# Performance work log

Measured on AMD Instinct MI355X. Metric: run time of the kernel, lower is better.

Reference implementation:

```python
"""One inference step of a hybrid diffusion / flow-matching backbone (DEPTH layers, shared weights).

Each layer: adaLN modulation (shift/scale/gate from SiLU(cond) @ w_mod), sandwich RMSNorm, a
parallel-branch token mixer (A: GQA with per-head q/k RMSNorm and 2-D axial rotary; B: bidirectional
multi-scale retention, chunkwise-recurrent; C: multi-head latent attention with low-rank KV and a
decoupled 2-D rotary key) fed by ONE combined input projection, branch outputs projected to D_MODEL,
merged by per-channel sigmoid gates, then one output projection; then a squared-ReLU MLP.
Context tokens are an un-noised prefix through the same weights: modulated by c_ctx, they read only
context; latent tokens read latent + all context keys in one softmax, and retention scans over latent
start from the final context states of the same direction.

Inputs:
  x_prompt (BATCH, SEQ, D_MODEL)             context tokens of new requests (group i)
  x_sample (DEC_BATCH, DEC_SEQ, D_MODEL)     noisy latent tokens, 64-wide grid (group ii)
  c        (DEC_BATCH, D_MODEL)              conditioning vectors of group ii
  cache_attn_k / cache_attn_v (DEC_BATCH, DEPTH, PAST_LEN, A_KV_HEADS, HEAD_DIM)
  state_ret_fwd / state_ret_bwd (DEC_BATCH, DEPTH, B_HEADS, B_QK_DIM, B_V_DIM)
  cache_mla_ckv   (DEC_BATCH, DEPTH, PAST_LEN, C_KV_RANK)
  cache_mla_krope (DEC_BATCH, DEPTH, PAST_LEN, C_ROPE_DIM)
  c_ctx (D_MODEL,) learned context modulation vector; then per-layer weights stacked on a DEPTH axis.
Output tuple:
  (y_prompt (BATCH, SEQ, D_MODEL), y_sample (DEC_BATCH, DEC_SEQ, D_MODEL),
   new_attn_k (BATCH, DEPTH, SEQ, A_KV_HEADS, HEAD_DIM), new_attn_v (same),
   new_ret_fwd (BATCH, DEPTH, B_HEADS, B_QK_DIM, B_V_DIM), new_ret_bwd (same),
   new_mla_ckv (BATCH, DEPTH, SEQ, C_KV_RANK), new_mla_krope (BATCH, DEPTH, SEQ, C_ROPE_DIM))
"""
import jax, jax.numpy as jnp
from jax import lax

D_MODEL = 2048
BATCH = 16
SEQ = 256
DEPTH = 4
DEC_BATCH = 2
DEC_SEQ = 4096
PAST_LEN = 512

GRID_W = 64
HEAD_DIM = 128
ROPE_THETA = 10000.0
EPS = 1e-6
Q_BLOCK = 128
A_HEADS = 8
A_KV_HEADS = 2
B_HEADS = 4
B_QK_DIM = 128
B_V_DIM = 256
B_CHUNK = 128
C_HEADS = 8
C_Q_RANK = 512
C_KV_RANK = 256
C_NOPE_DIM = 128
C_ROPE_DIM = 64
C_V_DIM = 128
D_FF = 4 * D_MODEL
N_BRANCH = 3
A_Q_W = A_HEADS * HEAD_DIM
A_KV_W = A_KV_HEADS * HEAD_DIM
B_QK_W = B_HEADS * B_QK_DIM
B_V_W = B_HEADS * B_V_DIM
GATE_W = N_BRANCH * D_MODEL
IN_WIDTH = A_Q_W + 2 * A_KV_W + 2 * B_QK_W + 2 * B_V_W + C_Q_RANK + C_KV_RANK + C_ROPE_DIM + GATE_W


def rms_norm(x, g):
    xf = x.astype(jnp.float32)
    y = xf * lax.rsqrt(jnp.mean(xf * xf, axis=-1, keepdims=True) + EPS)
    return (y * g.astype(jnp.float32)).astype(x.dtype)


def grid_positions(n_tokens):
    rows = n_tokens // GRID_W
    row = jnp.repeat(jnp.arange(rows, dtype=jnp.int32), GRID_W)
    col = jnp.tile(jnp.arange(GRID_W, dtype=jnp.int32), rows)
    return row, col


def rope_1d(x, pos):
    half = x.shape[-1] // 2
    inv = ROPE_THETA ** (-jnp.arange(half, dtype=jnp.float32) / half)
    ang = pos.astype(jnp.float32)[:, None] * inv[None, :]
    cos = jnp.cos(ang)[None, :, None, :]
    sin = jnp.sin(ang)[None, :, None, :]
    x1 = x[..., :half].astype(jnp.float32)
    x2 = x[..., half:].astype(jnp.float32)
    return jnp.concatenate([x1 * cos - x2 * sin, x2 * cos + x1 * sin], axis=-1).astype(x.dtype)


def rope_2d(x, row, col):
    h = x.shape[-1] // 2
    return jnp.concatenate([rope_1d(x[..., :h], row), rope_1d(x[..., h:], col)], axis=-1)


def block_attention(q, k, v, scale):
    b, nq, hq, dq = q.shape
    g = k.shape[2]
    rep = hq // g
    nblk = nq // Q_BLOCK
    qb = q.reshape(b, nblk, Q_BLOCK, g, rep, dq).transpose(1, 0, 2, 3, 4, 5)

    def one_block(qblk):
        s = jnp.einsum('bqgrd,bkgd->bgrqk', qblk, k, preferred_element_type=jnp.float32) * scale
        p = jax.nn.softmax(s, axis=-1).astype(v.dtype)
        return jnp.einsum('bgrqk,bkge->bqgre', p, v)

    o = lax.map(one_block, qb)
    return o.transpose(1, 0, 2, 3, 4, 5).reshape(b, nq, hq, v.shape[-1])


def retention_scan(q, k, v, log_gamma, s0):
    b, n, h, dk = q.shape
    dv = v.shape[-1]
    nc = n // B_CHUNK
    qc = q.reshape(b, nc, B_CHUNK, h, dk).astype(jnp.float32)
    kc = k.reshape(b, nc, B_CHUNK, h, dk).astype(jnp.float32) * (dk ** -0.5)
    vc = v.reshape(b, nc, B_CHUNK, h, dv).astype(jnp.float32)
    lg = log_gamma.astype(jnp.float32)
    idx = jnp.arange(B_CHUNK, dtype=jnp.float32)
    diff = idx[:, None] - idx[None, :]
    decay_in = jnp.where(diff[None] >= 0, jnp.exp(jnp.maximum(diff, 0.0)[None] * lg[:, None, None]), 0.0)
    q_decay = jnp.exp((idx + 1.0)[None, :] * lg[:, None])
    k_decay = jnp.exp((B_CHUNK - 1.0 - idx)[None, :] * lg[:, None])
    chunk_decay = jnp.exp(B_CHUNK * lg)
    scores = jnp.einsum('bnihd,bnjhd->bnhij', qc, kc) * decay_in
    o_inner = jnp.einsum('bnhij,bnjhe->bnihe', scores, vc)
    kv = jnp.einsum('bnjhd,hj,bnjhe->bnhde', kc, k_decay, vc)

    def step(s, kv_n):
        return chunk_decay[None, :, None, None] * s + kv_n, s

    s_final, s_prev = lax.scan(step, s0.astype(jnp.float32), jnp.moveaxis(kv, 1, 0))
    s_prev = jnp.moveaxis(s_prev, 0, 1)
    o_cross = jnp.einsum('bnihd,bnhde->bnihe', qc, s_prev) * q_decay.T[None, None, :, :, None]
    o = (o_inner + o_cross).reshape(b, n, h, dv).astype(v.dtype)
    return o, s_final


def bidir_retention(q, k, v, lg_f, lg_b, s0_f, s0_b):
    o_f, s_f = retention_scan(q, k, v, lg_f, s0_f)
    o_b, s_b = retention_scan(q[:, ::-1], k[:, ::-1], v[:, ::-1], lg_b, s0_b)
    return o_f + o_b[:, ::-1], s_f, s_b


def mixer(h, p, pos, ctx):
    b, n, _ = h.shape
    widths = [A_Q_W, A_KV_W, A_KV_W, B_QK_W, B_QK_W, B_V_W, B_V_W, C_Q_RANK, C_KV_RANK, C_ROPE_DIM]
    offsets = []
    acc = 0
    for w in widths:
        acc += w
        offsets.append(acc)
    proj = h @ p['w_in']
    a_q, a_k, a_v, b_q, b_k, b_v, b_g, c_ql, c_kvl, c_kr, gates = jnp.split(proj, offsets, axis=-1)

    a_q = rms_norm(a_q.reshape(b, n, A_HEADS, HEAD_DIM), p['attn_q_norm'])
    a_k = rms_norm(a_k.reshape(b, n, A_KV_HEADS, HEAD_DIM), p['attn_k_norm'])
    a_v = a_v.reshape(b, n, A_KV_HEADS, HEAD_DIM)
    b_q = b_q.reshape(b, n, B_HEADS, B_QK_DIM)
    b_k = b_k.reshape(b, n, B_HEADS, B_QK_DIM)
    b_v = b_v.reshape(b, n, B_HEADS, B_V_DIM)
    lg_f = jax.nn.log_sigmoid(p['ret_decay_fwd'].astype(jnp.float32))
    lg_b = jax.nn.log_sigmoid(p['ret_decay_bwd'].astype(jnp.float32))
    cq = rms_norm(c_ql, p['mla_q_norm']) @ p['w_mla_uq']
    cq = cq.reshape(b, n, C_HEADS, C_NOPE_DIM + C_ROPE_DIM)
    q_nope, q_rope = cq[..., :C_NOPE_DIM], cq[..., C_NOPE_DIM:]
    ckv = rms_norm(c_kvl, p['mla_kv_norm'])
    krope = c_kr

    if pos is None:
        keys_a, vals_a = a_k, a_v
        s0_f = jnp.zeros((b, B_HEADS, B_QK_DIM, B_V_DIM), jnp.float32)
        s0_b = s0_f
        ckv_all, krope_all = ckv, krope
    else:
        row, col = pos
        ctx_k, ctx_v, s0_f, s0_b, ctx_ckv, ctx_krope = ctx
        a_q = rope_2d(a_q, row, col)
        keys_a = jnp.concatenate([rope_2d(a_k, row, col), ctx_k.astype(a_k.dtype)], axis=1)
        vals_a = jnp.concatenate([a_v, ctx_v.astype(a_v.dtype)], axis=1)
        b_q = rope_2d(b_q, row, col)
        b_k = rope_2d(b_k, row, col)
        q_rope = rope_2d(q_rope, row, col)
        krope_lat = rope_2d(krope[:, :, None, :], row, col)[:, :, 0, :]
        ckv_all = jnp.concatenate([ckv, ctx_ckv.astype(ckv.dtype)], axis=1)
        krope_all = jnp.concatenate([krope_lat, ctx_krope.astype(krope.dtype)], axis=1)

    o_a = block_attention(a_q, keys_a, vals_a, HEAD_DIM ** -0.5).reshape(b, n, A_Q_W)

    o_b, s_f, s_b = bidir_retention(b_q, b_k, b_v, lg_f, lg_b, s0_f, s0_b)
    o_b = rms_norm(o_b, p['ret_gn'].reshape(B_HEADS, B_V_DIM)).reshape(b, n, B_V_W)
    o_b = jax.nn.silu(b_g) * o_b

    nk = ckv_all.shape[1]
    kv_up = (ckv_all @ p['w_mla_ukv']).reshape(b, nk, C_HEADS, C_NOPE_DIM + C_V_DIM)
    k_nope, v_c = kv_up[..., :C_NOPE_DIM], kv_up[..., C_NOPE_DIM:]
    k_c = jnp.concatenate([k_nope, jnp.broadcast_to(krope_all[:, :, None, :], (b, nk, C_HEADS, C_ROPE_DIM))], axis=-1)
    q_c = jnp.concatenate([q_nope, q_rope], axis=-1)
    o_c = block_attention(q_c, k_c, v_c, (C_NOPE_DIM + C_ROPE_DIM) ** -0.5).reshape(b, n, C_HEADS * C_V_DIM)

    g = jax.nn.sigmoid(gates.reshape(b, n, N_BRANCH, D_MODEL))
    merged = (g[:, :, 0] * (o_a @ p['w_branch_a'])
              + g[:, :, 1] * (o_b @ p['w_branch_b'])
              + g[:, :, 2] * (o_c @ p['w_branch_c']))
    out = merged @ p['w_out']
    if pos is None:
        return out, (a_k, a_v, s_f, s_b, ckv, krope)
    return out, None


def layer(x, mod, p, pos, ctx):
    shift1, scale1, gate1, shift2, scale2, gate2 = jnp.split(mod[:, None, :].astype(x.dtype), 6, axis=-1)
    h = rms_norm(x, p['g_pre_mix']) * (1.0 + scale1) + shift1
    m, new_ctx = mixer(h, p, pos, ctx)
    x = x + gate1 * rms_norm(m, p['g_post_mix'])
    h = rms_norm(x, p['g_pre_mlp']) * (1.0 + scale2) + shift2
    f = jnp.square(jax.nn.relu(h @ p['w_mlp_up'])) @ p['w_mlp_down']
    x = x + gate2 * rms_norm(f, p['g_post_mlp'])
    return x, new_ctx


def _normal(k, shape, scale):
    return jax.random.normal(k, shape, jnp.float32) * scale


def setup_inputs(seed: int = 0) -> dict:
    key = jax.random.key(seed)
    ks = jax.random.split(key, 40)
    D = D_MODEL
    base_decay = jnp.log(2.0 ** (5.0 + jnp.arange(B_HEADS, dtype=jnp.float32)) - 1.0)
    return {
        'x_prompt': _normal(ks[0], (BATCH, SEQ, D), 1.0),
        'x_sample': _normal(ks[1], (DEC_BATCH, DEC_SEQ, D), 1.0),
        'c': _normal(ks[2], (DEC_BATCH, D), 1.0),
        'cache_attn_k': _normal(ks[3], (DEC_BATCH, DEPTH, PAST_LEN, A_KV_HEADS, HEAD_DIM), 1.0),
        'cache_attn_v': _normal(ks[4], (DEC_BATCH, DEPTH, PAST_LEN, A_KV_HEADS, HEAD_DIM), 1.0),
        'state_ret_fwd': _normal(ks[5], (DEC_BATCH, DEPTH, B_HEADS, B_QK_DIM, B_V_DIM), 0.3),
        'state_ret_bwd': _normal(ks[6], (DEC_BATCH, DEPTH, B_HEADS, B_QK_DIM, B_V_DIM), 0.3),
        'cache_mla_ckv': _normal(ks[7], (DEC_BATCH, DEPTH, PAST_LEN, C_KV_RANK), 1.0),
        'cache_mla_krope': _normal(ks[8], (DEC_BATCH, DEPTH, PAST_LEN, C_ROPE_DIM), 1.0),
        'c_ctx': _normal(ks[9], (D,), 1.0),
        'w_mod': _normal(ks[10], (DEPTH, D, 6 * D), 0.5 * D ** -0.5),
        'b_mod': _normal(ks[11], (DEPTH, 6 * D), 0.02),
        'g_pre_mix': 1.0 + _normal(ks[12], (DEPTH, D), 0.02),
        'g_post_mix': 1.0 + _normal(ks[13], (DEPTH, D), 0.02),
        'g_pre_mlp': 1.0 + _normal(ks[14], (DEPTH, D), 0.02),
        'g_post_mlp': 1.0 + _normal(ks[15], (DEPTH, D), 0.02),
        'w_in': _normal(ks[16], (DEPTH, D, IN_WIDTH), D ** -0.5),
        'attn_q_norm': 1.0 + _normal(ks[17], (DEPTH, HEAD_DIM), 0.02),
        'attn_k_norm': 1.0 + _normal(ks[18], (DEPTH, HEAD_DIM), 0.02),
        'ret_decay_fwd': base_decay[None, :] + _normal(ks[19], (DEPTH, B_HEADS), 0.1),
        'ret_decay_bwd': base_decay[None, :] + _normal(ks[20], (DEPTH, B_HEADS), 0.1),
        'ret_gn': 1.0 + _normal(ks[21], (DEPTH, B_V_W), 0.02),
        'mla_q_norm': 1.0 + _normal(ks[22], (DEPTH, C_Q_RANK), 0.02),
        'mla_kv_norm': 1.0 + _normal(ks[23], (DEPTH, C_KV_RANK), 0.02),
        'w_mla_uq': _normal(ks[24], (DEPTH, C_Q_RANK, C_HEADS * (C_NOPE_DIM + C_ROPE_DIM)), C_Q_RANK ** -0.5),
        'w_mla_ukv': _normal(ks[25], (DEPTH, C_KV_RANK, C_HEADS * (C_NOPE_DIM + C_V_DIM)), C_KV_RANK ** -0.5),
        'w_branch_a': _normal(ks[26], (DEPTH, A_Q_W, D), A_Q_W ** -0.5),
        'w_branch_b': _normal(ks[27], (DEPTH, B_V_W, D), B_V_W ** -0.5),
        'w_branch_c': _normal(ks[28], (DEPTH, C_HEADS * C_V_DIM, D), (C_HEADS * C_V_DIM) ** -0.5),
        'w_out': _normal(ks[29], (DEPTH, D, D), D ** -0.5),
        'w_mlp_up': _normal(ks[30], (DEPTH, D, D_FF), D ** -0.5),
        'w_mlp_down': _normal(ks[31], (DEPTH, D_FF, D), D_FF ** -0.5),
    }


def reference(x_prompt, x_sample, c, cache_attn_k, cache_attn_v, state_ret_fwd, state_ret_bwd,
              cache_mla_ckv, cache_mla_krope, c_ctx, w_mod, b_mod, g_pre_mix, g_post_mix,
              g_pre_mlp, g_post_mlp, w_in, attn_q_norm, attn_k_norm, ret_decay_fwd, ret_decay_bwd,
              ret_gn, mla_q_norm, mla_kv_norm, w_mla_uq, w_mla_ukv, w_branch_a, w_branch_b,
              w_branch_c, w_out, w_mlp_up, w_mlp_down):
    row, col = grid_positions(x_sample.shape[1])
    y_p = x_prompt
    y_s = x_sample
    ak_l, av_l, sf_l, sb_l, ckv_l, kr_l = [], [], [], [], [], []
    for l in range(DEPTH):
        p = {
            'g_pre_mix': g_pre_mix[l], 'g_post_mix': g_post_mix[l],
            'g_pre_mlp': g_pre_mlp[l], 'g_post_mlp': g_post_mlp[l],
            'w_in': w_in[l], 'attn_q_norm': attn_q_norm[l], 'attn_k_norm': attn_k_norm[l],
            'ret_decay_fwd': ret_decay_fwd[l], 'ret_decay_bwd': ret_decay_bwd[l], 'ret_gn': ret_gn[l],
            'mla_q_norm': mla_q_norm[l], 'mla_kv_norm': mla_kv_norm[l],
            'w_mla_uq': w_mla_uq[l], 'w_mla_ukv': w_mla_ukv[l],
            'w_branch_a': w_branch_a[l], 'w_branch_b': w_branch_b[l], 'w_branch_c': w_branch_c[l],
            'w_out': w_out[l], 'w_mlp_up': w_mlp_up[l], 'w_mlp_down': w_mlp_down[l],
        }
        mod_ctx = (jax.nn.silu(c_ctx) @ w_mod[l] + b_mod[l])[None, :]
        y_p, (ak, av, sf, sb, ckv, kr) = layer(y_p, mod_ctx, p, None, None)
        ak_l.append(ak); av_l.append(av); sf_l.append(sf); sb_l.append(sb); ckv_l.append(ckv); kr_l.append(kr)
        mod_lat = jax.nn.silu(c) @ w_mod[l] + b_mod[l]
        ctx = (cache_attn_k[:, l], cache_attn_v[:, l], state_ret_fwd[:, l], state_ret_bwd[:, l],
               cache_mla_ckv[:, l], cache_mla_krope[:, l])
        y_s, _ = layer(y_s, mod_lat, p, (row, col), ctx)
    new_attn_k = jnp.stack(ak_l, axis=1)
    new_attn_v = jnp.stack(av_l, axis=1)
    new_ret_fwd = jnp.stack(sf_l, axis=1)
    new_ret_bwd = jnp.stack(sb_l, axis=1)
    new_mla_ckv = jnp.stack(ckv_l, axis=1)
    new_mla_krope = jnp.stack(kr_l, axis=1)
    return (y_p, y_s, new_attn_k, new_attn_v, new_ret_fwd, new_ret_bwd, new_mla_ckv, new_mla_krope)
```

## Files before the change

kernel.hip:

```cpp
#include <hip/hip_runtime.h>
#include <cstdio>
#include <cstdint>

#define LAS __attribute__((address_space(3)))
#define GAS __attribute__((address_space(1)))
typedef unsigned short bf16_t;
typedef short bf16x8 __attribute__((ext_vector_type(8)));
typedef short s16x4 __attribute__((ext_vector_type(4)));
typedef float f32x4 __attribute__((ext_vector_type(4)));
typedef float f32x2 __attribute__((ext_vector_type(2)));
typedef float f32x16 __attribute__((ext_vector_type(16)));
typedef unsigned u32x4 __attribute__((ext_vector_type(4)));
typedef unsigned u32x2 __attribute__((ext_vector_type(2)));

constexpr int DM = 2048, NCTX = 4096, NLAT = 8192, NTOK = 12288, DEPTH = 4, DFF = 8192;
constexpr int NPROJ = 11776;
constexpr int C_AQ = 0, C_AK = 1024, C_AV = 1280, C_BQ = 1536, C_BK = 2048, C_BV = 2560, C_BG = 3584, C_CQL = 4608, C_CKV = 5120, C_CKR = 5376, C_GATE = 5632;
constexpr int NALL = 13312;
constexpr int KVL = 4608;
constexpr float EPS = 1e-6f;
constexpr int NWAVES = 8, NTHR = 512;

constexpr size_t WS_CTL = 0, CTL_BYTES = 1u << 20;
constexpr size_t WS_MOD = CTL_BYTES;
constexpr size_t WS_WIN = 2u << 20;
constexpr size_t SZ_WIN = (size_t)NPROJ * DM * 2;
constexpr size_t WS_WUQ = WS_WIN + 4 * SZ_WIN;
constexpr size_t SZ_WUQ = (size_t)1536 * 512 * 2;
constexpr size_t WS_WUKV = WS_WUQ + 4 * SZ_WUQ;
constexpr size_t SZ_WUKV = (size_t)2048 * 256 * 2;
constexpr size_t WS_WBR = WS_WUKV + 4 * SZ_WUKV;
constexpr size_t SZ_WBR1 = (size_t)2048 * 1024 * 2;
constexpr size_t WS_WOUT = WS_WBR + 12 * SZ_WBR1;
constexpr size_t SZ_WOUT = (size_t)2048 * 2048 * 2;
constexpr size_t WS_WUP = WS_WOUT + 4 * SZ_WOUT;
constexpr size_t SZ_WUP = (size_t)8192 * 2048 * 2;
constexpr size_t WS_WDN = WS_WUP + 4 * SZ_WUP;
constexpr size_t WS_H = WS_WDN + 4 * SZ_WUP;
constexpr size_t WS_PROJ = WS_H + (size_t)NTOK * DM * 2;
constexpr size_t WS_KA = WS_PROJ + (size_t)NTOK * NPROJ * 2;
constexpr size_t WS_VA = WS_KA + (size_t)NALL * 256 * 2;
constexpr size_t WS_CKV = WS_VA + (size_t)NALL * 256 * 2;
constexpr size_t WS_KROPE = WS_CKV + (size_t)NALL * 256 * 2;
constexpr size_t WS_CQ = WS_KROPE + (size_t)NALL * 64 * 2;
constexpr size_t WS_KVUP = WS_CQ + (size_t)NTOK * 1536 * 2;
constexpr size_t WS_OABC = WS_KVUP + (size_t)NALL * 2048 * 2;
constexpr size_t SZ_O1 = (size_t)NTOK * 1024 * 2;
constexpr size_t WS_MERGED = WS_OABC + 3 * SZ_O1;
constexpr size_t WS_PART = WS_MERGED + (size_t)NTOK * DM * 2;
constexpr size_t SZ_PART1 = (size_t)NTOK * DM * 4;
constexpr size_t WS_END = WS_PART + 2 * SZ_PART1;
constexpr size_t RET_ST = 32768;
constexpr size_t WS_RKV = WS_PART;
constexpr size_t WS_RS = WS_PART + (size_t)96 * 4 * 2 * RET_ST * 4;
static_assert(WS_RS + (size_t)96 * 4 * 2 * RET_ST * 2 <= WS_END, "ws map");

constexpr int LDS_BYTES = 147456;
constexpr int LDSCTL_OFF = 131072;
constexpr int LDS_RS_OFF = 131072 + 1024;

__device__ __forceinline__ unsigned cvt_pk_bf16(float lo, float hi) { unsigned r; asm volatile("v_cvt_pk_bf16_f32 %0, %1, %2" : "=v"(r) : "v"(lo), "v"(hi)); return r; }
__device__ __forceinline__ float bf_lo(unsigned u) { return __uint_as_float(u << 16); }
__device__ __forceinline__ float bf_hi(unsigned u) { return __uint_as_float(u & 0xffff0000u); }
template <int X> __device__ __forceinline__ float swz_xor(float v) { return __int_as_float(__builtin_amdgcn_ds_swizzle(__float_as_int(v), 0x1f | (X << 10))); }
__device__ __forceinline__ float wave_sum(float v) {
    v += swz_xor<1>(v); v += swz_xor<2>(v); v += swz_xor<4>(v); v += swz_xor<8>(v); v += swz_xor<16>(v);
    auto rr = __builtin_amdgcn_permlane32_swap(__float_as_uint(v), __float_as_uint(v), false, false);
    return __uint_as_float(rr[0]) + __uint_as_float(rr[1]);
}
__device__ __forceinline__ float fast_exp(float x) { return __builtin_amdgcn_exp2f(x * 1.4426950408889634f); }
__device__ __forceinline__ float sigmoidf_(float x) { return __builtin_amdgcn_rcpf(1.0f + fast_exp(-x)); }
__device__ __forceinline__ float siluf_(float x) { return x * sigmoidf_(x); }
#define LDS_WAIT() asm volatile("s_waitcnt lgkmcnt(0)" ::: "memory")
#define VM_WAIT() asm volatile("s_waitcnt vmcnt(0)" ::: "memory")

#define XB_TMO      128
#define XB_XCNT(j)  (256  + 64 * (j))
#define XB_XSUB(j)  (1280 + 64 * (j))
#define XB_XGEN(j)  (2304 + 64 * (j))
#define XB_TOP      3328
#define XB_TOPGEN   3392
#define XCD_BAR_WORDS 3456
#define XB_SPIN_CAP (1u << 22)
__device__ __forceinline__ unsigned xb_ld(unsigned* p)              { return __hip_atomic_load(p, __ATOMIC_RELAXED, __HIP_MEMORY_SCOPE_AGENT); }
__device__ __forceinline__ unsigned xb_add(unsigned* p, unsigned v) { return __hip_atomic_fetch_add(p, v, __ATOMIC_RELAXED, __HIP_MEMORY_SCOPE_AGENT); }
__device__ __forceinline__ unsigned xb_xcc_id() { return (unsigned)__builtin_amdgcn_s_getreg((3 << 11) | 20) & 0xFu; }
#define XB_SPIN(cond, bar) do { unsigned _sp = 0; while (cond) { __builtin_amdgcn_s_sleep(1); \
    if ((++_sp & 255u) == 0u) { if (xb_ld(&(bar)[XB_TMO])) break; if (_sp > XB_SPIN_CAP) { atomicAdd(&(bar)[XB_TMO], 1u); break; } } } } while (0)
struct XcdBarrier { unsigned* bar; unsigned x; volatile LAS unsigned* st; };
__device__ __forceinline__ XcdBarrier xcd_barrier_post(unsigned* bar, volatile LAS unsigned* st) {
    XcdBarrier b; b.bar = bar; b.x = xb_xcc_id(); b.st = st;
    if (threadIdx.x == 0) (void)xb_add(&bar[XB_XCNT(b.x)], 1u);
    return b;
}
__device__ __forceinline__ void xcd_barrier_complete(unsigned* bar, unsigned x, unsigned& nloc, unsigned& nx) {
    const unsigned G = gridDim.x * gridDim.y * gridDim.z;
    unsigned sum, cnt, mine, sp = 0u;
    for (;;) {
        sum = 0u; cnt = 0u; mine = 0u;
#pragma unroll
        for (unsigned j = 0; j < 16; ++j) { const unsigned c = xb_ld(&bar[XB_XCNT(j)]); sum += c; cnt += (c > 0u) ? 1u : 0u; mine = (j == x) ? c : mine; }
        if (sum == G) break;
        __builtin_amdgcn_s_sleep(1);
        if ((++sp & 255u) == 0u) { if (xb_ld(&bar[XB_TMO])) break; if (sp > XB_SPIN_CAP) { atomicAdd(&bar[XB_TMO], 1u); break; } }
    }
    nloc = mine > 0u ? mine : 1u; nx = cnt > 0u ? cnt : 1u;
}
__device__ __forceinline__ void xcd_barrier(const XcdBarrier& b, const bool leader) {
    asm volatile("s_waitcnt vmcnt(0)" ::: "memory");
    __syncthreads();
    if (leader) {
        unsigned* bar = b.bar;
        __builtin_amdgcn_s_waitcnt(0);
        unsigned nloc = b.st[0], nx = b.st[1];
        if (nloc == 0u) { xcd_barrier_complete(bar, b.x, nloc, nx); b.st[0] = nloc; b.st[1] = nx; }
        const unsigned old = xb_add(&bar[XB_XSUB(b.x)], 1u);
        const unsigned gen = old / nloc;
        if (old + 1u == (gen + 1u) * nloc) {
            __builtin_amdgcn_fence(__ATOMIC_RELEASE, "agent");
            asm volatile("s_waitcnt vmcnt(0)" ::: "memory");
            const unsigned og = xb_add(&bar[XB_TOP], 1u);
            const unsigned tg = og / nx;
            if (og + 1u == (tg + 1u) * nx) xb_add(&bar[XB_TOPGEN], 1u);
            else XB_SPIN(xb_ld(&bar[XB_TOPGEN]) == tg, bar);
            __builtin_amdgcn_fence(__ATOMIC_ACQUIRE, "agent");
            xb_add(&bar[XB_XGEN(b.x)], 1u);
            asm volatile("s_waitcnt vmcnt(0)" ::: "memory");
        } else {
            XB_SPIN(xb_ld(&bar[XB_XGEN(b.x)]) == gen, bar);
            __builtin_amdgcn_fence(__ATOMIC_ACQUIRE, "agent");
            asm volatile("s_waitcnt vmcnt(0)" ::: "memory");
        }
    }
    __syncthreads();
}

namespace pg8 {
constexpr int BM = 256, BK = 64, HALF = 128, HTB = HALF * BK * 2, STAGE_BYTES = 8 * HTB, NXCD = 8, WGM = 8;
__host__ __device__ __forceinline__ int lds_byte(int r, int c) { const int st = (r >> 4) * 2 + (c >> 5), rr = r & 15, cc = c & 31, ob = rr * 64 + cc * 2; return st * 1024 + (ob ^ (((ob >> 9) & 1) << 5)); }
__host__ __device__ __forceinline__ void stage_rc(int b, int& R, int& C) { const int st = b / 1024, sb = b % 1024, swz = sb ^ (((sb >> 9) & 1) << 5); R = (st >> 1) * 16 + swz / 64; C = (st & 1) * 32 + (swz % 64) / 2; }
__host__ __device__ __forceinline__ int perm32(int rho) { const int n = rho >> 4, i = rho & 15; return 8 * (i >> 2) + 4 * n + (i & 3); }

struct Unit { int pm, pn, z; };
template <int M, int N, int NZ, bool ZINNER>
__device__ __forceinline__ bool next_unit(int k, int G, int c, Unit& u) {
    constexpr int nM = M / BM, nN = N / BM, nNx = ZINNER ? nN : nN * NZ, nwg = nM * nNx;
    int i, z;
    if (ZINNER) { i = k / NZ; z = k - i * NZ; } else { i = k; z = 0; }
    const int L = i * G + c; if (L >= nwg) return false;
    int wgid = L; { constexpr int q = nwg / NXCD, r = nwg % NXCD; const int xcd = wgid % NXCD, off = wgid / NXCD; wgid = (xcd < r ? xcd * (q + 1) : r * (q + 1) + (xcd - r) * q) + off; }
    constexpr int nig = WGM * nNx; const int gid = wgid / nig, fm = gid * WGM, gsz = (nM - fm) < WGM ? (nM - fm) : WGM;
    u.pm = fm + ((wgid % nig) % gsz); const int pnx = (wgid % nig) / gsz;
    if (ZINNER) { u.pn = pnx; u.z = z; } else { u.z = pnx / nN; u.pn = pnx - u.z * nN; }
    return true;
}

template <int ACT  > struct EpiBf16 {
    static constexpr bool PERM = true;
    bf16_t* O; int ldc; size_t zstride;
    __device__ __forceinline__ void operator()(const f32x4 (&acc)[2][2][4][2], const Unit& u, int wr, int wc, int fr, int fq) const {
        const int row0 = u.pm * BM + wr * 64 + fr; const int col0 = u.pn * BM + wc * 32 + 8 * fq; bf16_t* Oz = O + (size_t)u.z * zstride;
#pragma unroll
        for (int ai = 0; ai < 2; ++ai)
#pragma unroll
            for (int m = 0; m < 4; ++m) { bf16_t* rowp = Oz + (size_t)(row0 + ai * HALF + m * 16) * ldc + col0;
#pragma unroll
                for (int bj = 0; bj < 2; ++bj) { f32x4 v0 = acc[ai][bj][m][0], v1 = acc[ai][bj][m][1];
                    if (ACT == 1) {
#pragma unroll
                        for (int j = 0; j < 4; ++j) { const float a = fmaxf(v0[j], 0.f), b = fmaxf(v1[j], 0.f); v0[j] = a * a; v1[j] = b * b; } }
                    u32x4 w; w.x = cvt_pk_bf16(v0[0], v0[1]); w.y = cvt_pk_bf16(v0[2], v0[3]); w.z = cvt_pk_bf16(v1[0], v1[1]); w.w = cvt_pk_bf16(v1[2], v1[3]);
                    *(u32x4*)(rowp + bj * HALF) = w; } }
    }
};
struct EpiF32Z {
    static constexpr bool PERM = false;
    float* C; int ldc; size_t zstride;
    __device__ __forceinline__ void operator()(const f32x4 (&acc)[2][2][4][2], const Unit& u, int wr, int wc, int fr, int fq) const {
        const int row0 = u.pm * BM + wr * 64 + fr, col0 = u.pn * BM + wc * 32 + 4 * fq; float* Cz = C + (size_t)u.z * zstride;
#pragma unroll
        for (int ai = 0; ai < 2; ++ai)
#pragma unroll
            for (int m = 0; m < 4; ++m) { float* rowp = Cz + (size_t)(row0 + ai * HALF + m * 16) * ldc + col0;
#pragma unroll
                for (int bj = 0; bj < 2; ++bj)
#pragma unroll
                    for (int n = 0; n < 2; ++n) *(f32x4*)(rowp + bj * HALF + n * 16) = acc[ai][bj][m][n]; }
    }
};
struct EpiBranch {
    static constexpr bool PERM = true;
    const bf16_t* gates; int ldg;
    float* scr; bf16_t* O;
    __device__ __forceinline__ void operator()(const f32x4 (&acc)[2][2][4][2], const Unit& u, int wr, int wc, int fr, int fq) const {
        const int row0 = u.pm * BM + wr * 64 + fr; const int col0 = u.pn * BM + wc * 32 + 8 * fq;
#pragma unroll
        for (int ai = 0; ai < 2; ++ai)
#pragma unroll
            for (int m = 0; m < 4; ++m) { const size_t row = (size_t)(row0 + ai * HALF + m * 16);
#pragma unroll
                for (int bj = 0; bj < 2; ++bj) { const int col = col0 + bj * HALF;
                    const u32x4 g = *(const u32x4*)(gates + row * ldg + (size_t)u.z * 2048 + col);
                    f32x4 v0 = acc[ai][bj][m][0], v1 = acc[ai][bj][m][1];
                    v0[0] *= sigmoidf_(bf_lo(g.x)); v0[1] *= sigmoidf_(bf_hi(g.x)); v0[2] *= sigmoidf_(bf_lo(g.y)); v0[3] *= sigmoidf_(bf_hi(g.y));
                    v1[0] *= sigmoidf_(bf_lo(g.z)); v1[1] *= sigmoidf_(bf_hi(g.z)); v1[2] *= sigmoidf_(bf_lo(g.w)); v1[3] *= sigmoidf_(bf_hi(g.w));
                    float* sp = scr + row * 2048 + col;
                    if (u.z != 0) { v0 += *(const f32x4*)sp; v1 += *(const f32x4*)(sp + 4); }
                    if (u.z != 2) { *(f32x4*)sp = v0; *(f32x4*)(sp + 4) = v1; }
                    else { u32x4 w; w.x = cvt_pk_bf16(v0[0], v0[1]); w.y = cvt_pk_bf16(v0[2], v0[3]); w.z = cvt_pk_bf16(v1[0], v1[1]); w.w = cvt_pk_bf16(v1[2], v1[3]);
                        *(u32x4*)(O + row * 2048 + col) = w; } } }
    }
};

template <class Epi, int M, int N, int LDA, int LDB, int KU, int NZ, bool ZINNER, size_t AZS, size_t BZS, bool ALIGN_EPI = true>
__device__ __forceinline__ void gemm_phase(LAS unsigned char* lds, const int tid, const void* Aptr, const void* Bptr, int G, int c, const Epi& E) {
    const char* const Abase = (const char*)Aptr; const char* const Bbase = (const char*)Bptr;
    const int wid = __builtin_amdgcn_readfirstlane(tid >> 6), lane = tid & 63, wr = wid >> 2, wc = wid & 3, fr = lane & 15, fq = lane >> 4;
    constexpr int nt = KU / BK;
    unsigned voffA[2], voffB[2];
#pragma unroll
    for (int i = 0; i < 2; ++i) { int R, C; stage_rc(tid * 16 + i * 8192, R, C); const int Rb = Epi::PERM ? ((R & ~31) + perm32(R & 31)) : R;
        voffA[i] = (unsigned)(R * LDA + C) * 2u; voffB[i] = (unsigned)(Rb * LDB + C) * 2u; }
    constexpr size_t kstep = (size_t)(BK * 2);
    constexpr size_t hstepA = (size_t)HALF * LDA * 2, hstepB = (size_t)HALF * LDB * 2;
    constexpr size_t tstepA = 2 * hstepA, tstepB = 2 * hstepB;
    const unsigned ldsw = (unsigned)wid * 1024u;
    const int aoff = lds_byte(wr * 64 + fr, fq * 8), boff = lds_byte(wc * 32 + fr, fq * 8);
#define PG8_SA(b, h) (((b) * 2 + (h)) * HTB)
#define PG8_SB(b, h) ((4 + (b) * 2 + (h)) * HTB)
#define PG8_STAGE(bufoff, gbase, voff) do { _Pragma("unroll") for (int _i = 0; _i < 2; ++_i) \
        __builtin_amdgcn_global_load_lds((const unsigned*)((const char*)(gbase) + (voff)[_i]), (LAS unsigned*)(lds + (bufoff) + ldsw + _i * 8192), 16, 0, 0); } while (0)
#define PG8_LDA(dst, b, h) do { _Pragma("unroll") for (int m = 0; m < 4; ++m) _Pragma("unroll") for (int k = 0; k < 2; ++k) dst[m][k] = *(const LAS bf16x8*)(lds + PG8_SA(b, h) + aoff + m * 2048 + k * 1024); } while (0)
#define PG8_LDB(dst, b, h) do { _Pragma("unroll") for (int n = 0; n < 2; ++n) _Pragma("unroll") for (int k = 0; k < 2; ++k) dst[n][k] = *(const LAS bf16x8*)(lds + PG8_SB(b, h) + boff + n * 2048 + k * 1024); } while (0)
#define PG8_MMA(ai, bj, At, Bt) do { __builtin_amdgcn_s_setprio(1); _Pragma("unroll") for (int m = 0; m < 4; ++m) _Pragma("unroll") for (int n = 0; n < 2; ++n) _Pragma("unroll") for (int k = 0; k < 2; ++k) \
        acc[ai][bj][m][n] = __builtin_amdgcn_mfma_f32_16x16x32_bf16(Bt[n][k], At[m][k], acc[ai][bj][m][n], 0, 0, 0); __builtin_amdgcn_s_setprio(0); } while (0)
#define PG8_WAIT_V(n) asm volatile("s_waitcnt vmcnt(" #n ")" ::: "memory")
#define PG8_WAIT_L(n) asm volatile("s_waitcnt lgkmcnt(" #n ")" ::: "memory")
#define PG8_BAR __builtin_amdgcn_s_barrier()
#define PG8_SCHED __builtin_amdgcn_sched_barrier(0)
    Unit cur, nxt; int ui = 0;
    if (!next_unit<M, N, NZ, ZINNER>(0, G, c, cur)) return;
    f32x4 acc[2][2][4][2];
#pragma unroll
    for (int a = 0; a < 2; ++a)
#pragma unroll
        for (int b = 0; b < 2; ++b)
#pragma unroll
            for (int m = 0; m < 4; ++m)
#pragma unroll
                for (int n = 0; n < 2; ++n) acc[a][b][m][n] = (f32x4){0.f, 0.f, 0.f, 0.f};
    bf16x8 At[4][2], B0[2][2], B1[2][2];
    const char* cA = Abase + (size_t)cur.z * AZS + (size_t)cur.pm * tstepA; const char* cB = Bbase + (size_t)cur.z * BZS + (size_t)cur.pn * tstepB;
    PG8_STAGE(PG8_SB(0, 0), cB, voffB); PG8_STAGE(PG8_SB(0, 1), cB + hstepB, voffB); PG8_STAGE(PG8_SA(0, 0), cA, voffA); PG8_STAGE(PG8_SA(0, 1), cA + hstepA, voffA);
    if (wr == 1) PG8_BAR;
    PG8_WAIT_V(2); PG8_BAR;
    PG8_STAGE(PG8_SB(1, 0), cB + kstep, voffB); PG8_STAGE(PG8_SA(1, 0), cA + kstep, voffA); PG8_STAGE(PG8_SB(1, 1), cB + hstepB + kstep, voffB);
    PG8_WAIT_V(6); PG8_BAR;
    for (;;) {
        const bool has_next = next_unit<M, N, NZ, ZINNER>(ui + 1, G, c, nxt);
        const char* nA = has_next ? Abase + (size_t)nxt.z * AZS + (size_t)nxt.pm * tstepA : cA; const char* nB = has_next ? Bbase + (size_t)nxt.z * BZS + (size_t)nxt.pn * tstepB : cB;
#pragma nounroll
        for (int t = 0; t < nt; t += 2) {
            const bool last = (t == nt - 2);
            const char* a1 = cA + (size_t)(t + 1) * kstep;
            const char* a2 = last ? nA : cA + (size_t)(t + 2) * kstep; const char* b2 = last ? nB : cB + (size_t)(t + 2) * kstep;
            const char* a3 = a2 + kstep; const char* b3 = b2 + kstep;
            PG8_LDB(B0, 0, 0); PG8_LDB(B1, 0, 1); PG8_SCHED; PG8_LDA(At, 0, 0); PG8_STAGE(PG8_SA(1, 1), a1 + hstepA, voffA);
            PG8_WAIT_V(8); PG8_WAIT_L(0); PG8_BAR; PG8_MMA(0, 0, At, B0); PG8_MMA(0, 1, At, B1); PG8_BAR; PG8_SCHED;
            PG8_LDA(At, 0, 1); PG8_STAGE(PG8_SB(0, 0), b2, voffB); PG8_STAGE(PG8_SB(0, 1), b2 + hstepB, voffB); PG8_STAGE(PG8_SA(0, 0), a2, voffA);
            PG8_WAIT_V(8); PG8_WAIT_L(0); PG8_BAR; PG8_MMA(1, 0, At, B0); PG8_MMA(1, 1, At, B1); PG8_BAR; PG8_SCHED;
            PG8_LDB(B0, 1, 0); PG8_LDB(B1, 1, 1); PG8_SCHED; PG8_LDA(At, 1, 0); PG8_STAGE(PG8_SA(0, 1), a2 + hstepA, voffA);
            PG8_WAIT_V(8); PG8_WAIT_L(0); PG8_BAR; PG8_MMA(0, 0, At, B0); PG8_MMA(0, 1, At, B1); PG8_BAR; PG8_SCHED;
            PG8_LDA(At, 1, 1); PG8_STAGE(PG8_SB(1, 0), b3, voffB); PG8_STAGE(PG8_SB(1, 1), b3 + hstepB, voffB); PG8_STAGE(PG8_SA(1, 0), a3, voffA);
            PG8_WAIT_V(8); PG8_WAIT_L(0); PG8_BAR; PG8_MMA(1, 0, At, B0); PG8_MMA(1, 1, At, B1); PG8_BAR; PG8_SCHED;
        }
        if constexpr (ALIGN_EPI) { if (wr == 0) PG8_BAR; }
        E(acc, cur, wr, wc, fr, fq);
        if (!has_next) break;
#pragma unroll
        for (int a = 0; a < 2; ++a)
#pragma unroll
            for (int b = 0; b < 2; ++b)
#pragma unroll
                for (int m = 0; m < 4; ++m)
#pragma unroll
                    for (int n = 0; n < 2; ++n) acc[a][b][m][n] = (f32x4){0.f, 0.f, 0.f, 0.f};
        cur = nxt; cA = nA; cB = nB; ++ui;
        if constexpr (ALIGN_EPI) { if (wr == 1) PG8_BAR; }
    }
    PG8_WAIT_V(0);
    if constexpr (!ALIGN_EPI) { if (wr == 0) PG8_BAR; }
    PG8_BAR;
#undef PG8_SA
#undef PG8_SB
#undef PG8_STAGE
#undef PG8_LDA
#undef PG8_LDB
#undef PG8_MMA
#undef PG8_WAIT_V
#undef PG8_WAIT_L
#undef PG8_BAR
#undef PG8_SCHED
}
}

namespace att {
constexpr int NW = 8, QBLK = 32, KVBLK = 64;
constexpr int SHM_T = KVBLK * 128 * 2;
#define KSWZ(row, colB) ((row) * 256 + ((colB) ^ (((row) & 7) << 4)))
#define SBAR() __builtin_amdgcn_sched_barrier(0)
__device__ __forceinline__ int crow(int r, int hi) { return (r & 3) + 8 * (r >> 2) + 4 * hi; }
__device__ __forceinline__ int v_st(int k, int c) { const int kk = (k & ~0xC) | ((k & 4) << 1) | ((k & 8) >> 1); return ((kk >> 3) * 4 + (c >> 5)) * 512 + ((kk & 7) * 32 + (c & 31)) * 2; }
__device__ __forceinline__ int v_rd_base(int lane) { return ((lane & 3) << 3) | (((lane >> 2) & 3) << 6) | (((lane >> 4) & 1) << 5) | (((lane >> 5) & 1) << 8); }
constexpr int v_rd_off(int d0, int ks, int half) { return d0 * 512 + ks * 4096 + half * 2048; }
template <int OFF> __device__ __forceinline__ s16x4 tr_read(int vb) {
    s16x4 r; asm volatile("ds_read_b64_tr_b16 %0, %1 offset:%2" : "=&v"(r) : "v"(vb), "i"(OFF) : "memory"); return r;
}
#define PKLH(L, H) (bf16x8){L[0], L[1], L[2], L[3], H[0], H[1], H[2], H[3]}
template <int D0> __device__ __forceinline__ void pv_one(f32x16& od, int vb, bf16x8 pa0, bf16x8 pa1, bf16x8 pa2, bf16x8 pa3) {
    const s16x4 l0 = tr_read<v_rd_off(D0, 0, 0)>(vb), h0 = tr_read<v_rd_off(D0, 0, 1)>(vb), l1 = tr_read<v_rd_off(D0, 1, 0)>(vb), h1 = tr_read<v_rd_off(D0, 1, 1)>(vb);
    const s16x4 l2 = tr_read<v_rd_off(D0, 2, 0)>(vb), h2 = tr_read<v_rd_off(D0, 2, 1)>(vb), l3 = tr_read<v_rd_off(D0, 3, 0)>(vb), h3 = tr_read<v_rd_off(D0, 3, 1)>(vb);
    asm volatile("s_waitcnt lgkmcnt(0)" ::: "memory"); SBAR();
    od = __builtin_amdgcn_mfma_f32_32x32x16_bf16(pa0, PKLH(l0, h0), od, 0, 0, 0);
    od = __builtin_amdgcn_mfma_f32_32x32x16_bf16(pa1, PKLH(l1, h1), od, 0, 0, 0);
    od = __builtin_amdgcn_mfma_f32_32x32x16_bf16(pa2, PKLH(l2, h2), od, 0, 0, 0);
    od = __builtin_amdgcn_mfma_f32_32x32x16_bf16(pa3, PKLH(l3, h3), od, 0, 0, 0);
}
__device__ __forceinline__ void pv_d0(f32x16* o, int vb, bf16x8 pa0, bf16x8 pa1, bf16x8 pa2, bf16x8 pa3) {
    pv_one<0>(o[0], vb, pa0, pa1, pa2, pa3); pv_one<1>(o[1], vb, pa0, pa1, pa2, pa3); pv_one<2>(o[2], vb, pa0, pa1, pa2, pa3); pv_one<3>(o[3], vb, pa0, pa1, pa2, pa3);
}
__device__ __forceinline__ void p_to_frags(const f32x16& p0, const f32x16& p1, bf16x8& pa0, bf16x8& pa1, bf16x8& pa2, bf16x8& pa3) {
#define PK4(P, BASE, OUT) do { unsigned a0 = cvt_pk_bf16(P[BASE + 0], P[BASE + 1]), a1 = cvt_pk_bf16(P[BASE + 2], P[BASE + 3]);   \
    unsigned b0 = cvt_pk_bf16(P[BASE + 4], P[BASE + 5]), b1 = cvt_pk_bf16(P[BASE + 6], P[BASE + 7]);                              \
    auto r0 = __builtin_amdgcn_permlane32_swap(a0, b0, false, false); auto r1 = __builtin_amdgcn_permlane32_swap(a1, b1, false, false); \
    u32x4 w = {r0[0], r1[0], r0[1], r1[1]}; OUT = *reinterpret_cast<bf16x8*>(&w); } while (0)
    PK4(p0, 0, pa0); PK4(p0, 8, pa1); PK4(p1, 0, pa2); PK4(p1, 8, pa3);
#undef PK4
}
template <int DQK> struct Cfg { static constexpr float SCALE = DQK == 128 ? 0.088388347648318440f : 0.072168783648703220f; static constexpr float THR = 8.f; };
template <int DQK>
__device__ __forceinline__ void partialSM(f32x16& p0, f32x16& p1, float& m_reg, float& mn, float& alpha) {
    constexpr float SCALE = Cfg<DQK>::SCALE, THR = Cfg<DQK>::THR;
    constexpr float C = SCALE * 1.4426950408889634f;
    float pmax = p0[0];
#pragma unroll
    for (int r = 1; r < 16; ++r) pmax = fmaxf(pmax, p0[r]);
#pragma unroll
    for (int r = 0; r < 16; ++r) pmax = fmaxf(pmax, p1[r]);
    { auto rr = __builtin_amdgcn_permlane32_swap(__float_as_uint(pmax), __float_as_uint(pmax), false, false);
      pmax = fmaxf(__uint_as_float(rr[0]), __uint_as_float(rr[1])); }
    if (__builtin_expect(__all(pmax - m_reg <= THR / SCALE), 1)) { mn = m_reg; alpha = 1.f; }
    else { mn = fmaxf(m_reg, pmax); alpha = __builtin_amdgcn_exp2f((m_reg - mn) * C); m_reg = mn; }
    float mnC = -mn * C;
#pragma unroll
    for (int r = 0; r < 16; ++r) p0[r] = fmaf(p0[r], C, mnC);
#pragma unroll
    for (int r = 0; r < 16; ++r) p1[r] = fmaf(p1[r], C, mnC);
#pragma unroll
    for (int r = 0; r < 16; ++r) p0[r] = __builtin_amdgcn_exp2f(p0[r]);
}
__device__ __forceinline__ void finishSM(f32x16& p0, f32x16& p1, float alpha, float& l_reg, bf16x8& pa0, bf16x8& pa1, bf16x8& pa2, bf16x8& pa3) {
#pragma unroll
    for (int r = 0; r < 16; ++r) p1[r] = __builtin_amdgcn_exp2f(p1[r]);
    float ps = 0;
#pragma unroll
    for (int r = 0; r < 16; ++r) ps += p0[r];
#pragma unroll
    for (int r = 0; r < 16; ++r) ps += p1[r];
    { auto rr = __builtin_amdgcn_permlane32_swap(__float_as_uint(ps), __float_as_uint(ps), false, false);
      ps = __uint_as_float(rr[0]) + __uint_as_float(rr[1]); }
    l_reg = l_reg * alpha + ps;
    p_to_frags(p0, p1, pa0, pa1, pa2, pa3);
}
template <int DQK>
__device__ __forceinline__ void qkt(f32x16& p0, f32x16& p1, const LAS char* Ks, const LAS char* Rs, const bf16x8* qr, int r32, int hi) {
    p0 = f32x16{}; p1 = f32x16{};
#pragma unroll
    for (int d0 = 0; d0 < 8; ++d0) { const int cb = (d0 * 16 + hi * 8) * 2;
        const bf16x8 b0 = *reinterpret_cast<const LAS bf16x8*>(Ks + KSWZ(r32, cb));
        const bf16x8 b1 = *reinterpret_cast<const LAS bf16x8*>(Ks + KSWZ(32 + r32, cb));
        p0 = __builtin_amdgcn_mfma_f32_32x32x16_bf16(b0, qr[d0], p0, 0, 0, 0);
        p1 = __builtin_amdgcn_mfma_f32_32x32x16_bf16(b1, qr[d0], p1, 0, 0, 0); }
    if constexpr (DQK == 192) {
#pragma unroll
        for (int d0 = 0; d0 < 4; ++d0) { const int cb = (d0 * 16 + hi * 8) * 2;
            const bf16x8 b0 = *reinterpret_cast<const LAS bf16x8*>(Rs + KSWZ(r32, cb));
            const bf16x8 b1 = *reinterpret_cast<const LAS bf16x8*>(Rs + KSWZ(32 + r32, cb));
            p0 = __builtin_amdgcn_mfma_f32_32x32x16_bf16(b0, qr[8 + d0], p0, 0, 0, 0);
            p1 = __builtin_amdgcn_mfma_f32_32x32x16_bf16(b1, qr[8 + d0], p1, 0, 0, 0); }
    }
}
template <int DQK> constexpr int attn_lds_bytes() { return 4 * SHM_T + (DQK == 192 ? 2 * SHM_T : 0) + NW * 64 * 4; }

template <int DQK, int LDQ, int LDK, int LDV, int LDO>
__device__ __forceinline__ void attn_body(const bf16_t* __restrict__ Qb, const bf16_t* __restrict__ Kh, const bf16_t* __restrict__ Rh, const bf16_t* __restrict__ Vh,
                                          bf16_t* __restrict__ Ob, int seq, LAS char* lds, const int tid) {
    constexpr int ND = DQK / 16;
    const int wid = tid >> 6, lane = tid & 63, r32 = lane & 31, hi = lane >> 5;
    LAS char* V_lds = lds; LAS char* K_lds = lds + 2 * SHM_T; LAS char* R_lds = lds + 4 * SHM_T;
    LAS float* wsl = (LAS float*)(lds + 4 * SHM_T + (DQK == 192 ? 2 * SHM_T : 0)) + wid * 64; LAS float* li_l = wsl; LAS float* al_l = wsl + 32;
    float m_reg = -1e30f, l_reg = 0; f32x16 o[4] = {}; bf16x8 qr[ND];
    const bf16_t* Qw = Qb + (long)(wid * QBLK + r32) * LDQ + hi * 8;
#pragma unroll
    for (int d0 = 0; d0 < ND; ++d0) qr[d0] = *reinterpret_cast<const bf16x8*>(Qw + d0 * 16);
    const int sr = tid >> 4, sc = (tid & 15) * 8, vst0 = v_st(sr, sc), vst1 = v_st(32 + sr, sc);
    const int rr = tid >> 3, rc = (tid & 7) * 8;
    const int vb0 = (int)(uintptr_t)V_lds + v_rd_base(lane);
    struct { bf16x8 vs0, vs1, ks0, ks1, rs; } sr_[2];
#define SLOAD(i, k0) do { sr_[i].vs0 = *reinterpret_cast<const bf16x8*>(&Vh[(long)((k0) + sr) * LDV + sc]); sr_[i].vs1 = *reinterpret_cast<const bf16x8*>(&Vh[(long)((k0) + 32 + sr) * LDV + sc]); \
    sr_[i].ks0 = *reinterpret_cast<const bf16x8*>(&Kh[(long)((k0) + sr) * LDK + sc]); sr_[i].ks1 = *reinterpret_cast<const bf16x8*>(&Kh[(long)((k0) + 32 + sr) * LDK + sc]); \
    if constexpr (DQK == 192) sr_[i].rs = *reinterpret_cast<const bf16x8*>(&Rh[(long)((k0) + rr) * 64 + rc]); } while (0)
#define SWRITE(b, i) do { *(LAS bf16x8*)(V_lds + (b) * SHM_T + vst0) = sr_[i].vs0; *(LAS bf16x8*)(V_lds + (b) * SHM_T + vst1) = sr_[i].vs1; const int kc = sc * 2; \
    *(LAS bf16x8*)(K_lds + (b) * SHM_T + KSWZ(sr, kc)) = sr_[i].ks0; *(LAS bf16x8*)(K_lds + (b) * SHM_T + KSWZ(32 + sr, kc)) = sr_[i].ks1; \
    if constexpr (DQK == 192) *(LAS bf16x8*)(R_lds + (b) * SHM_T + KSWZ(rr, rc * 2)) = sr_[i].rs; } while (0)
#define SWAIT() do { if constexpr (DQK == 192) asm volatile("s_waitcnt vmcnt(5)" ::: "memory"); else asm volatile("s_waitcnt vmcnt(4)" ::: "memory"); } while (0)
#define RESC(a) do { if (__any((a) < 1.f)) { if (hi == 0) al_l[r32] = (a); asm volatile("s_waitcnt lgkmcnt(0)" ::: "memory"); \
    _Pragma("unroll") for (int d = 0; d < 4; ++d) _Pragma("unroll") for (int r = 0; r < 16; ++r) o[d][r] *= al_l[crow(r, hi)]; } } while (0)
    f32x16 pA0, pA1, pB0, pB1; float mnA, mnB, alA, alB; bf16x8 pa0, pa1, pa2, pa3; const int NT = seq / KVBLK;
    constexpr int SE = 0, SO = 1;
    SLOAD(SE, 0); asm volatile("s_waitcnt vmcnt(0)" ::: "memory"); SWRITE(0, SE); __syncthreads();
    qkt<DQK>(pA0, pA1, K_lds, R_lds, qr, r32, hi); partialSM<DQK>(pA0, pA1, m_reg, mnA, alA);
    SLOAD(SO, KVBLK); if (2 < NT) SLOAD(SE, 2 * KVBLK);
    SWAIT(); SWRITE(1, SO); __syncthreads();
    for (int j = 1; j + 1 < NT; j += 2) {
        SBAR(); qkt<DQK>(pB0, pB1, K_lds + SHM_T, R_lds + SHM_T, qr, r32, hi);
        finishSM(pA0, pA1, alA, l_reg, pa0, pa1, pa2, pa3); SBAR();
        SLOAD(SO, (j + 2) * KVBLK); SBAR();
        pv_d0(o, vb0, pa0, pa1, pa2, pa3); partialSM<DQK>(pB0, pB1, m_reg, mnB, alB);
        __syncthreads(); SWAIT(); SWRITE(0, SE);
        RESC(alB); __syncthreads();
        SBAR(); qkt<DQK>(pA0, pA1, K_lds, R_lds, qr, r32, hi);
        finishSM(pB0, pB1, alB, l_reg, pa0, pa1, pa2, pa3); SBAR();
        if (j + 3 < NT) SLOAD(SE, (j + 3) * KVBLK); SBAR();
        pv_d0(o, vb0 + SHM_T, pa0, pa1, pa2, pa3); partialSM<DQK>(pA0, pA1, m_reg, mnA, alA);
        __syncthreads(); SWAIT(); SWRITE(1, SO);
        RESC(alA); __syncthreads();
    }
    SBAR(); qkt<DQK>(pB0, pB1, K_lds + SHM_T, R_lds + SHM_T, qr, r32, hi);
    finishSM(pA0, pA1, alA, l_reg, pa0, pa1, pa2, pa3); SBAR();
    pv_d0(o, vb0, pa0, pa1, pa2, pa3); partialSM<DQK>(pB0, pB1, m_reg, mnB, alB);
    __syncthreads(); RESC(alB);
    finishSM(pB0, pB1, alB, l_reg, pa0, pa1, pa2, pa3); SBAR();
    pv_d0(o, vb0 + SHM_T, pa0, pa1, pa2, pa3);
    if (hi == 0) li_l[r32] = l_reg; asm volatile("s_waitcnt lgkmcnt(0)" ::: "memory");
    float rli[16];
#pragma unroll
    for (int r = 0; r < 16; ++r) rli[r] = __builtin_amdgcn_rcpf(li_l[crow(r, hi)]);
    bf16_t* Ow = Ob + (long)(wid * QBLK) * LDO;
#pragma unroll
    for (int r = 0; r < 16; ++r) { const int orow = crow(r, hi);
#pragma unroll
        for (int d0 = 0; d0 < 4; ++d0) Ow[(long)orow * LDO + d0 * 32 + r32] = (bf16_t)(cvt_pk_bf16(o[d0][r] * rli[r], 0.f) & 0xffffu); }
    __syncthreads();
#undef SLOAD
#undef SWRITE
#undef SWAIT
#undef RESC
}
template <int DQK, int LDQ, int LDK, int LDV, int LDO>
__device__ __forceinline__ void attn_simple(const bf16_t* __restrict__ Qb, const bf16_t* __restrict__ Kh, const bf16_t* __restrict__ Rh, const bf16_t* __restrict__ Vh,
                                            bf16_t* __restrict__ Ob, int seq, LAS char* lds, const int tid) {
    constexpr int ND = DQK / 16;
    const int wid = tid >> 6, lane = tid & 63, r32 = lane & 31, hi = lane >> 5;
    LAS char* V_lds = lds; LAS char* K_lds = lds + 2 * SHM_T; LAS char* R_lds = lds + 4 * SHM_T;
    LAS float* wsl = (LAS float*)(lds + 4 * SHM_T + (DQK == 192 ? 2 * SHM_T : 0)) + wid * 64; LAS float* li_l = wsl; LAS float* al_l = wsl + 32;
    float m_reg = -1e30f, l_reg = 0; f32x16 o[4] = {}; bf16x8 qr[ND];
    const bf16_t* Qw = Qb + (long)(wid * QBLK + r32) * LDQ + hi * 8;
#pragma unroll
    for (int d0 = 0; d0 < ND; ++d0) qr[d0] = *reinterpret_cast<const bf16x8*>(Qw + d0 * 16);
    const int sr = tid >> 4, sc = (tid & 15) * 8, vst0 = v_st(sr, sc), vst1 = v_st(32 + sr, sc);
    const int rr = tid >> 3, rc = (tid & 7) * 8;
    const int vb0 = (int)(uintptr_t)V_lds + v_rd_base(lane);
    bf16x8 vs0, vs1, ks0, ks1, rs;
#define SLOAD(k0) do { vs0 = *reinterpret_cast<const bf16x8*>(&Vh[(long)((k0) + sr) * LDV + sc]); vs1 = *reinterpret_cast<const bf16x8*>(&Vh[(long)((k0) + 32 + sr) * LDV + sc]); \
    ks0 = *reinterpret_cast<const bf16x8*>(&Kh[(long)((k0) + sr) * LDK + sc]); ks1 = *reinterpret_cast<const bf16x8*>(&Kh[(long)((k0) + 32 + sr) * LDK + sc]); \
    if constexpr (DQK == 192) rs = *reinterpret_cast<const bf16x8*>(&Rh[(long)((k0) + rr) * 64 + rc]); } while (0)
#define SWRITE(b) do { *(LAS bf16x8*)(V_lds + (b) * SHM_T + vst0) = vs0; *(LAS bf16x8*)(V_lds + (b) * SHM_T + vst1) = vs1; const int kc = sc * 2; \
    *(LAS bf16x8*)(K_lds + (b) * SHM_T + KSWZ(sr, kc)) = ks0; *(LAS bf16x8*)(K_lds + (b) * SHM_T + KSWZ(32 + sr, kc)) = ks1; \
    if constexpr (DQK == 192) *(LAS bf16x8*)(R_lds + (b) * SHM_T + KSWZ(rr, rc * 2)) = rs; } while (0)
    const int NT = seq / KVBLK;
    SLOAD(0); asm volatile("s_waitcnt vmcnt(0)" ::: "memory"); SWRITE(0); __syncthreads();
    if (1 < NT) SLOAD(KVBLK);
    for (int j = 0; j < NT; ++j) {
        const int b = j & 1;
        f32x16 p0, p1; float mn, alpha; bf16x8 pa0, pa1, pa2, pa3;
        qkt<DQK>(p0, p1, K_lds + b * SHM_T, R_lds + b * SHM_T, qr, r32, hi);
        partialSM<DQK>(p0, p1, m_reg, mn, alpha);
        if (__any(alpha < 1.f)) { if (hi == 0) al_l[r32] = alpha; asm volatile("s_waitcnt lgkmcnt(0)" ::: "memory");
#pragma unroll
            for (int d = 0; d < 4; ++d)
#pragma unroll
                for (int r = 0; r < 16; ++r) o[d][r] *= al_l[crow(r, hi)]; }
        finishSM(p0, p1, alpha, l_reg, pa0, pa1, pa2, pa3);
        if (j + 1 < NT) SWRITE(b ^ 1);
        if (j + 2 < NT) SLOAD((j + 2) * KVBLK);
        pv_d0(o, vb0 + b * SHM_T, pa0, pa1, pa2, pa3);
        __syncthreads();
    }
    if (hi == 0) li_l[r32] = l_reg; asm volatile("s_waitcnt lgkmcnt(0)" ::: "memory");
    float rli[16];
#pragma unroll
    for (int r = 0; r < 16; ++r) rli[r] = __builtin_amdgcn_rcpf(li_l[crow(r, hi)]);
    bf16_t* Ow = Ob + (long)(wid * QBLK) * LDO;
#pragma unroll
    for (int r = 0; r < 16; ++r) { const int orow = crow(r, hi);
#pragma unroll
        for (int d0 = 0; d0 < 4; ++d0) Ow[(long)orow * LDO + d0 * 32 + r32] = (bf16_t)(cvt_pk_bf16(o[d0][r] * rli[r], 0.f) & 0xffffu); }
    __syncthreads();
#undef SLOAD
#undef SWRITE
}
}

struct Params {
    const float* in[32];
    float* out; unsigned char* ws;
    int ph_lo, ph_hi;
};
enum { I_XP = 0, I_XS, I_C, I_CAK, I_CAV, I_SRF, I_SRB, I_CCKV, I_CKR, I_CCTX, I_WMOD, I_BMOD, I_GPMIX, I_GPOMIX, I_GPMLP, I_GPOMLP, I_WIN, I_AQN, I_AKN, I_RDF, I_RDB, I_RGN,
       I_MQN, I_MKVN, I_WUQ, I_WUKV, I_WBA, I_WBB, I_WBC, I_WOUT, I_WUP, I_WDN };
constexpr size_t O_YP = 0, O_YS = 8388608, O_NAK = 25165824, O_NAV = O_NAK + 4194304, O_NRF = O_NAV + 4194304, O_NRB = O_NRF + 8388608, O_NCKV = O_NRB + 8388608, O_NKR = O_NCKV + 4194304, O_END = O_NKR + 1048576;

typedef const __attribute__((address_space(4))) Params CParams;
struct Ctx {
    LAS unsigned char* lds; int tid, lane, wave, bid, G;
    CParams* p;
};

__device__ __forceinline__ void transpose_item(const float* W, int K, int N, bf16_t* WT, int n_shift_from, int n_shift, LAS float* scr, int item, int lane) {
    const int nblk = N / 32, kb = item / nblk, nb = item - kb * nblk, k0 = 64 * kb, n0 = 32 * nb;
#pragma unroll 8
    for (int i = 0; i < 32; ++i) { const int kk = 2 * i + (lane >> 5); scr[kk * 33 + (lane & 31)] = W[(size_t)(k0 + kk) * N + n0 + (lane & 31)]; }
    LDS_WAIT(); asm volatile("" ::: "memory");
    const int c = lane & 7; const int r0 = n0 + (n0 >= n_shift_from ? n_shift : 0);
#pragma unroll
    for (int j = 0; j < 4; ++j) { const int n = (lane >> 3) + 8 * j; const LAS float* s = scr + (8 * c) * 33 + n;
        u32x4 o; o.x = cvt_pk_bf16(s[0 * 33], s[1 * 33]); o.y = cvt_pk_bf16(s[2 * 33], s[3 * 33]); o.z = cvt_pk_bf16(s[4 * 33], s[5 * 33]); o.w = cvt_pk_bf16(s[6 * 33], s[7 * 33]);
        *(u32x4*)(WT + (size_t)(r0 + n) * K + k0 + 8 * c) = o; }
    LDS_WAIT(); asm volatile("" ::: "memory");
}
__device__ __forceinline__ void phase_prologue(const Ctx& F) {
    CParams& P = *F.p; unsigned char* ws = P.ws;
    {
        LAS float* sv = (LAS float*)F.lds;
        LAS float* red = (LAS float*)(F.lds + 32768);
        for (int i = F.tid; i < 3 * 2048; i += NTHR) { const int v = i >> 11, k = i & 2047; const float x = (v == 0) ? P.in[I_CCTX][k] : P.in[I_C][(v - 1) * 2048 + k]; sv[i] = siluf_(x); }
        __syncthreads();
        float* MOD = (float*)(ws + WS_MOD);
        const int c4 = F.tid & 15, kq = F.tid >> 4;
        for (int it = F.bid; it < 4 * 192; it += F.G) {
            const int l = it / 192, cg = it - l * 192;
            const float* w = P.in[I_WMOD] + (size_t)l * 2048 * 12288 + cg * 64 + c4 * 4;
            f32x4 a0 = {0, 0, 0, 0}, a1 = a0, a2 = a0;
#pragma unroll 8
            for (int kk = 0; kk < 64; ++kk) { const int k = kq + 32 * kk; const f32x4 wv = *(const f32x4*)(w + (size_t)k * 12288);
                a0 += wv * sv[k]; a1 += wv * sv[2048 + k]; a2 += wv * sv[4096 + k]; }
#pragma unroll
            for (int j = 0; j < 4; ++j) { red[(kq * 3 + 0) * 64 + c4 * 4 + j] = a0[j]; red[(kq * 3 + 1) * 64 + c4 * 4 + j] = a1[j]; red[(kq * 3 + 2) * 64 + c4 * 4 + j] = a2[j]; }
            __syncthreads();
            if (F.tid < 192) { const int v = F.tid >> 6, col = F.tid & 63; float s = 0.f;
#pragma unroll 8
                for (int q = 0; q < 32; ++q) s += red[(q * 3 + v) * 64 + col];
                MOD[((size_t)l * 3 + v) * 12288 + cg * 64 + col] = s + P.in[I_BMOD][(size_t)l * 12288 + cg * 64 + col]; }
            __syncthreads();
        }
    }
    {
        LAS float* scr = (LAS float*)(F.lds + F.wave * 16384);
        const int gw = F.bid * NWAVES + F.wave, NGW = F.G * NWAVES;
        constexpr int I_IN = 32 * 362, I_UQ = 8 * 48, I_UKV = 4 * 64, I_BR = 16 * 64, I_OUT = 32 * 64, I_UP = 32 * 256, I_DN = 128 * 64;
        constexpr int PER_L = I_IN + I_UQ + I_UKV + 3 * I_BR + I_OUT + I_UP + I_DN;
        for (int it = gw; it < 4 * PER_L; it += NGW) {
            const int l = it / PER_L; int r = it - l * PER_L;
            if (r < I_IN) { transpose_item(P.in[I_WIN] + (size_t)l * 2048 * 11584, 2048, 11584, (bf16_t*)(ws + WS_WIN + l * SZ_WIN), 5440, 192, scr, r, F.lane); continue; } r -= I_IN;
            if (r < I_UQ) { transpose_item(P.in[I_WUQ] + (size_t)l * 512 * 1536, 512, 1536, (bf16_t*)(ws + WS_WUQ + l * SZ_WUQ), 1 << 30, 0, scr, r, F.lane); continue; } r -= I_UQ;
            if (r < I_UKV) { transpose_item(P.in[I_WUKV] + (size_t)l * 256 * 2048, 256, 2048, (bf16_t*)(ws + WS_WUKV + l * SZ_WUKV), 1 << 30, 0, scr, r, F.lane); continue; } r -= I_UKV;
            if (r < 3 * I_BR) { const int z = r / I_BR; r -= z * I_BR; transpose_item(P.in[I_WBA + z] + (size_t)l * 1024 * 2048, 1024, 2048, (bf16_t*)(ws + WS_WBR + (l * 3 + z) * SZ_WBR1), 1 << 30, 0, scr, r, F.lane); continue; } r -= 3 * I_BR;
            if (r < I_OUT) { transpose_item(P.in[I_WOUT] + (size_t)l * 2048 * 2048, 2048, 2048, (bf16_t*)(ws + WS_WOUT + l * SZ_WOUT), 1 << 30, 0, scr, r, F.lane); continue; } r -= I_OUT;
            if (r < I_UP) { transpose_item(P.in[I_WUP] + (size_t)l * 2048 * 8192, 2048, 8192, (bf16_t*)(ws + WS_WUP + l * SZ_WUP), 1 << 30, 0, scr, r, F.lane); continue; } r -= I_UP;
            transpose_item(P.in[I_WDN] + (size_t)l * 8192 * 2048, 8192, 2048, (bf16_t*)(ws + WS_WDN + l * SZ_WUP), 1 << 30, 0, scr, r, F.lane);
        }
    }
}

__device__ __forceinline__ void norm_phase(const Ctx& F, const float* xin_ctx, const float* xin_lat, const bf16_t* o0, const bf16_t* o1, float* X, bf16_t* H,
                                           const float* modA, int gate_off, const float* gA, const float* modB, int scale_off, int shift_off, const float* gB) {
    const int gw = F.bid * NWAVES + F.wave, NGW = F.G * NWAVES;
    for (int r = gw; r < NTOK; r += NGW) {
        const int v = r < NCTX ? 0 : 1 + ((r - NCTX) >> 12);
        const float* xr = r < NCTX ? xin_ctx + (size_t)r * DM : xin_lat + (size_t)(r - NCTX) * DM;
        f32x4 x[8];
#pragma unroll
        for (int j = 0; j < 8; ++j) x[j] = *(const f32x4*)(xr + (F.lane + 64 * j) * 4);
        if (o0) {
            f32x4 o[8]; float ss = 0.f;
#pragma unroll
            for (int j = 0; j < 8; ++j) { const u32x2 pa = *(const u32x2*)(o0 + (size_t)r * DM + (F.lane + 64 * j) * 4), pb = *(const u32x2*)(o1 + (size_t)r * DM + (F.lane + 64 * j) * 4);
                o[j] = (f32x4){bf_lo(pa.x) + bf_lo(pb.x), bf_hi(pa.x) + bf_hi(pb.x), bf_lo(pa.y) + bf_lo(pb.y), bf_hi(pa.y) + bf_hi(pb.y)};
                ss += (o[j][0] * o[j][0] + o[j][1] * o[j][1]) + (o[j][2] * o[j][2] + o[j][3] * o[j][3]); }
            const float rs = 1.0f / sqrtf(wave_sum(ss) * (1.0f / DM) + EPS);
#pragma unroll
            for (int j = 0; j < 8; ++j) { const int c = (F.lane + 64 * j) * 4; const f32x4 ga = *(const f32x4*)(gA + c), gt = *(const f32x4*)(modA + (size_t)v * 12288 + gate_off + c);
                x[j] += gt * (o[j] * rs * ga); }
        }
#pragma unroll
        for (int j = 0; j < 8; ++j) *(f32x4*)(X + (size_t)r * DM + (F.lane + 64 * j) * 4) = x[j];
        if (gB) {
            float ss = 0.f;
#pragma unroll
            for (int j = 0; j < 8; ++j) ss += (x[j][0] * x[j][0] + x[j][1] * x[j][1]) + (x[j][2] * x[j][2] + x[j][3] * x[j][3]);
            const float rs = 1.0f / sqrtf(wave_sum(ss) * (1.0f / DM) + EPS);
#pragma unroll
            for (int j = 0; j < 8; ++j) { const int c = (F.lane + 64 * j) * 4; const f32x4 gb = *(const f32x4*)(gB + c);
                const f32x4 sc = *(const f32x4*)(modB + (size_t)v * 12288 + scale_off + c), sh = *(const f32x4*)(modB + (size_t)v * 12288 + shift_off + c);
                const f32x4 h = (x[j] * rs * gb) * (sc + 1.0f) + sh;
                u32x2 w; w.x = cvt_pk_bf16(h[0], h[1]); w.y = cvt_pk_bf16(h[2], h[3]);
                *(u32x2*)(H + (size_t)r * DM + c) = w; }
        }
    }
}

struct RopeCS { float c0, s0, c1, s1; };
__device__ __forceinline__ RopeCS rope_cs128(int lane, int prow, int pcol) {
    const int i0 = (2 * lane) & 31; const float pos = (float)((lane >> 5) ? pcol : prow);
    const float r0 = pos * __builtin_amdgcn_exp2f(-(float)i0 * (13.287712379549449f / 32.0f)) * 0.15915494309189535f;
    const float r1 = pos * __builtin_amdgcn_exp2f(-(float)(i0 + 1) * (13.287712379549449f / 32.0f)) * 0.15915494309189535f;
    RopeCS t; t.c0 = __builtin_amdgcn_cosf(r0); t.s0 = __builtin_amdgcn_sinf(r0); t.c1 = __builtin_amdgcn_cosf(r1); t.s1 = __builtin_amdgcn_sinf(r1);
    if ((lane & 16) == 0) { t.s0 = -t.s0; t.s1 = -t.s1; }
    return t;
}
__device__ __forceinline__ RopeCS rope_cs64(int g, int prow, int pcol) {
    const int i0 = (2 * g) & 15; const float pos = (float)((g >> 4) ? pcol : prow);
    const float r0 = pos * __builtin_amdgcn_exp2f(-(float)i0 * (13.287712379549449f / 16.0f)) * 0.15915494309189535f;
    const float r1 = pos * __builtin_amdgcn_exp2f(-(float)(i0 + 1) * (13.287712379549449f / 16.0f)) * 0.15915494309189535f;
    RopeCS t; t.c0 = __builtin_amdgcn_cosf(r0); t.s0 = __builtin_amdgcn_sinf(r0); t.c1 = __builtin_amdgcn_cosf(r1); t.s1 = __builtin_amdgcn_sinf(r1);
    if ((g & 8) == 0) { t.s0 = -t.s0; t.s1 = -t.s1; }
    return t;
}
__device__ __forceinline__ void rope128(float& y0, float& y1, const RopeCS& t) { const float p0 = swz_xor<16>(y0), p1 = swz_xor<16>(y1); y0 = y0 * t.c0 + p0 * t.s0; y1 = y1 * t.c1 + p1 * t.s1; }
__device__ __forceinline__ void rope64(float& y0, float& y1, const RopeCS& t) { const float p0 = swz_xor<8>(y0), p1 = swz_xor<8>(y1); y0 = y0 * t.c0 + p0 * t.s0; y1 = y1 * t.c1 + p1 * t.s1; }
struct PPRow { unsigned uq[10], uv[2], ub[8], ukr; u32x4 ucq; u32x2 ukv; };
__device__ __forceinline__ void pp_load(PPRow& R, const unsigned* P32, int lane) {
#pragma unroll
    for (int hd = 0; hd < 10; ++hd) R.uq[hd] = P32[hd * 64 + lane];
#pragma unroll
    for (int j = 0; j < 2; ++j) R.uv[j] = P32[C_AV / 2 + j * 64 + lane];
#pragma unroll
    for (int hd = 0; hd < 8; ++hd) R.ub[hd] = P32[C_BQ / 2 + hd * 64 + lane];
    R.ucq = *(const u32x4*)(P32 + C_CQL / 2 + 4 * lane); R.ukv = *(const u32x2*)(P32 + C_CKV / 2 + 2 * lane); R.ukr = P32[C_CKR / 2 + (lane & 31)];
}
template <bool DRY>
__device__ __forceinline__ void phase_postproj(const Ctx& F, int l) {
    CParams& P = *F.p; unsigned char* ws = P.ws;
    bf16_t* PROJ = (bf16_t*)(ws + WS_PROJ); bf16_t* KA = (bf16_t*)(ws + WS_KA); bf16_t* VA = (bf16_t*)(ws + WS_VA); bf16_t* CKV = (bf16_t*)(ws + WS_CKV); bf16_t* KR = (bf16_t*)(ws + WS_KROPE);
    const int gw = F.bid * NWAVES + F.wave, NGW = F.G * NWAVES, lane = F.lane;
    const f32x2 qn = *(const f32x2*)(P.in[I_AQN] + l * 128 + 2 * lane), kn = *(const f32x2*)(P.in[I_AKN] + l * 128 + 2 * lane);
    const f32x4 mq0 = *(const f32x4*)(P.in[I_MQN] + l * 512 + 8 * lane), mq1 = *(const f32x4*)(P.in[I_MQN] + l * 512 + 8 * lane + 4), mkv = *(const f32x4*)(P.in[I_MKVN] + l * 256 + 4 * lane);
    PPRow cur, nxt;
    if (gw < NTOK) pp_load(cur, (const unsigned*)(PROJ + (size_t)gw * NPROJ), lane);
    for (int r = gw; r < NTOK; r += NGW) {
        if (r + NGW < NTOK) pp_load(nxt, (const unsigned*)(PROJ + (size_t)(r + NGW) * NPROJ), lane);
        const bool lat = r >= NCTX; const int lr = r - NCTX, b = lr >> 12, n = lr & 4095, prow = n >> 6, pcol = n & 63;
        const int arow = lat ? NCTX + b * KVL + n : r;
        const int cb = r >> 8, cs = r & 255;
        unsigned* P32 = DRY ? (unsigned*)((bf16_t*)(ws + WS_PART) + (size_t)r * 5632) : (unsigned*)(PROJ + (size_t)r * NPROJ);
        RopeCS t128, t64;
        if (lat) { t128 = rope_cs128(lane, prow, pcol); t64 = rope_cs64(lane & 31, prow, pcol); }
        float y0[10], y1[10], ss[10];
#pragma unroll
        for (int hd = 0; hd < 10; ++hd) { y0[hd] = bf_lo(cur.uq[hd]); y1[hd] = bf_hi(cur.uq[hd]); ss[hd] = y0[hd] * y0[hd] + y1[hd] * y1[hd]; }
#pragma unroll
        for (int hd = 0; hd < 10; ++hd) ss[hd] = wave_sum(ss[hd]);
#pragma unroll
        for (int hd = 0; hd < 10; ++hd) {
            const float rs = 1.0f / sqrtf(ss[hd] * (1.0f / 128.0f) + EPS); const f32x2 gn = hd < 8 ? qn : kn;
            float a0 = y0[hd] * rs * gn[0], a1 = y1[hd] * rs * gn[1];
            if (lat) rope128(a0, a1, t128);
            if (hd < 8) P32[hd * 64 + lane] = cvt_pk_bf16(a0, a1);
            else { const int kvh = hd - 8; ((unsigned*)(KA + (size_t)arow * 256))[kvh * 64 + lane] = cvt_pk_bf16(a0, a1);
                if (!lat) *(f32x2*)(P.out + O_NAK + (((size_t)cb * 4 + l) * 256 + cs) * 256 + kvh * 128 + 2 * lane) = (f32x2){a0, a1}; }
        }
#pragma unroll
        for (int j = 0; j < 2; ++j) { const unsigned u = cur.uv[j]; ((unsigned*)(VA + (size_t)arow * 256))[j * 64 + lane] = u;
            if (!lat) *(f32x2*)(P.out + O_NAV + (((size_t)cb * 4 + l) * 256 + cs) * 256 + j * 128 + 2 * lane) = (f32x2){bf_lo(u), bf_hi(u)}; }
#pragma unroll
        for (int hd = 0; hd < 8; ++hd) {
            if (!lat && hd < 4) continue;
            float a0 = bf_lo(cur.ub[hd]), a1 = bf_hi(cur.ub[hd]);
            if (lat) rope128(a0, a1, t128);
            if (hd >= 4) { a0 *= 0.08838834764831845f; a1 *= 0.08838834764831845f; }
            P32[C_BQ / 2 + hd * 64 + lane] = cvt_pk_bf16(a0, a1);
        }
        { u32x4 u = cur.ucq;
          float y[8] = {bf_lo(u.x), bf_hi(u.x), bf_lo(u.y), bf_hi(u.y), bf_lo(u.z), bf_hi(u.z), bf_lo(u.w), bf_hi(u.w)}; float s2 = 0.f;
#pragma unroll
          for (int i = 0; i < 8; ++i) s2 += y[i] * y[i];
          const float rs = 1.0f / sqrtf(wave_sum(s2) * (1.0f / 512.0f) + EPS);
          u.x = cvt_pk_bf16(y[0] * rs * mq0[0], y[1] * rs * mq0[1]); u.y = cvt_pk_bf16(y[2] * rs * mq0[2], y[3] * rs * mq0[3]);
          u.z = cvt_pk_bf16(y[4] * rs * mq1[0], y[5] * rs * mq1[1]); u.w = cvt_pk_bf16(y[6] * rs * mq1[2], y[7] * rs * mq1[3]);
          *(u32x4*)(P32 + C_CQL / 2 + 4 * lane) = u; }
        { const u32x2 u = cur.ukv;
          float y[4] = {bf_lo(u.x), bf_hi(u.x), bf_lo(u.y), bf_hi(u.y)};
          const float rs = 1.0f / sqrtf(wave_sum((y[0] * y[0] + y[1] * y[1]) + (y[2] * y[2] + y[3] * y[3])) * (1.0f / 256.0f) + EPS);
#pragma unroll
          for (int i = 0; i < 4; ++i) y[i] *= rs * mkv[i];
          u32x2 w; w.x = cvt_pk_bf16(y[0], y[1]); w.y = cvt_pk_bf16(y[2], y[3]);
          *(u32x2*)(CKV + (size_t)arow * 256 + 4 * lane) = w;
          if (!lat) *(f32x4*)(P.out + O_NCKV + (((size_t)cb * 4 + l) * 256 + cs) * 256 + 4 * lane) = (f32x4){y[0], y[1], y[2], y[3]}; }
        { float a0 = bf_lo(cur.ukr), a1 = bf_hi(cur.ukr);
          if (lat) rope64(a0, a1, t64);
          if (lane < 32) { ((unsigned*)(KR + (size_t)arow * 64))[lane] = cvt_pk_bf16(a0, a1);
              if (!lat) *(f32x2*)(P.out + O_NKR + (((size_t)cb * 4 + l) * 256 + cs) * 64 + 2 * lane) = (f32x2){a0, a1}; } }
        cur = nxt;
    }
    for (int r = gw; r < 1024; r += NGW) {
        const int b = r >> 9, j = r & 511; const size_t arow = NCTX + (size_t)b * KVL + 4096 + j; const size_t src = ((size_t)b * 4 + l) * 512 + j;
        { const f32x4 k = *(const f32x4*)(P.in[I_CAK] + src * 256 + 4 * lane), v = *(const f32x4*)(P.in[I_CAV] + src * 256 + 4 * lane), c = *(const f32x4*)(P.in[I_CCKV] + src * 256 + 4 * lane);
          u32x2 w; w.x = cvt_pk_bf16(k[0], k[1]); w.y = cvt_pk_bf16(k[2], k[3]); *(u32x2*)(KA + arow * 256 + 4 * lane) = w;
          w.x = cvt_pk_bf16(v[0], v[1]); w.y = cvt_pk_bf16(v[2], v[3]); *(u32x2*)(VA + arow * 256 + 4 * lane) = w;
          w.x = cvt_pk_bf16(c[0], c[1]); w.y = cvt_pk_bf16(c[2], c[3]); *(u32x2*)(CKV + arow * 256 + 4 * lane) = w; }
        if (lane < 16) { const f32x4 k = *(const f32x4*)(P.in[I_CKR] + src * 64 + 4 * lane); u32x2 w; w.x = cvt_pk_bf16(k[0], k[1]); w.y = cvt_pk_bf16(k[2], k[3]); *(u32x2*)(KR + arow * 64 + 4 * lane) = w; }
    }
}

__device__ __forceinline__ float log_sigmoid_(float x) { return -__logf(1.0f + __expf(-x)); }
template <int SCALE_MODE>
__device__ __forceinline__ void stage_vtile(LAS char* dst, const bf16_t* src, int ld, int tid, float lg2, int jbase) {
#pragma unroll
    for (int i = 0; i < 2; ++i) { const int p = tid + 512 * i, k = p >> 4, c8 = (p & 15) * 8;
        u32x4 u = *(const u32x4*)(src + (size_t)k * ld + c8);
        if (SCALE_MODE != 0) { const float jj = (float)(jbase + k); const float f = __builtin_amdgcn_exp2f(lg2 * (SCALE_MODE == 1 ? (127.0f - jj) : jj));
            u.x = cvt_pk_bf16(bf_lo(u.x) * f, bf_hi(u.x) * f); u.y = cvt_pk_bf16(bf_lo(u.y) * f, bf_hi(u.y) * f); u.z = cvt_pk_bf16(bf_lo(u.z) * f, bf_hi(u.z) * f); u.w = cvt_pk_bf16(bf_lo(u.w) * f, bf_hi(u.w) * f); }
        *(LAS u32x4*)(dst + att::v_st(k, c8)) = u; }
}
__device__ __forceinline__ void ret_kv_unit(const Ctx& F, int l, int u) {
    CParams& P = *F.p; unsigned char* ws = P.ws;
    const int c = u >> 2, h = u & 3, row0 = c * 128, tid = F.tid, lane = F.lane, w = F.wave;
    const bf16_t* PROJ = (const bf16_t*)(ws + WS_PROJ);
    const float lgf2 = log_sigmoid_(P.in[I_RDF][l * 4 + h]) * 1.4426950408889634f, lgb2 = log_sigmoid_(P.in[I_RDB][l * 4 + h]) * 1.4426950408889634f;
    LAS char* lds = (LAS char*)F.lds;
#pragma nounroll
    for (int jt = 0; jt < 2; ++jt) {
        const bf16_t* ksrc = PROJ + (size_t)(row0 + jt * 64) * NPROJ + C_BK + h * 128;
        stage_vtile<1>(lds + jt * 16384, ksrc, NPROJ, tid, lgf2, jt * 64);
        stage_vtile<2>(lds + 32768 + jt * 16384, ksrc, NPROJ, tid, lgb2, jt * 64);
#pragma nounroll
        for (int eh = 0; eh < 2; ++eh) stage_vtile<0>(lds + 65536 + (jt * 2 + eh) * 16384, PROJ + (size_t)(row0 + jt * 64) * NPROJ + C_BV + h * 256 + eh * 128, NPROJ, tid, 0.f, 0);
    }
    __syncthreads();
    const int dblk = w & 3, eh = w >> 2;
    f32x16 accF[4] = {}, accB[4] = {};
#pragma nounroll
    for (int jt = 0; jt < 2; ++jt) {
        const int vbF = (int)(uintptr_t)lds + jt * 16384 + att::v_rd_base(lane) + dblk * 512, vbB = 32768 + vbF, vbV = 65536 + (jt * 2 + eh) * 16384 + att::v_rd_base(lane);
#define KVSTEP(KS) do { \
        const s16x4 fl = att::tr_read<att::v_rd_off(0, KS, 0)>(vbF), fh = att::tr_read<att::v_rd_off(0, KS, 1)>(vbF), bl = att::tr_read<att::v_rd_off(0, KS, 0)>(vbB), bh = att::tr_read<att::v_rd_off(0, KS, 1)>(vbB); \
        const s16x4 v0l = att::tr_read<att::v_rd_off(0, KS, 0)>(vbV), v0h = att::tr_read<att::v_rd_off(0, KS, 1)>(vbV), v1l = att::tr_read<att::v_rd_off(1, KS, 0)>(vbV), v1h = att::tr_read<att::v_rd_off(1, KS, 1)>(vbV); \
        const s16x4 v2l = att::tr_read<att::v_rd_off(2, KS, 0)>(vbV), v2h = att::tr_read<att::v_rd_off(2, KS, 1)>(vbV), v3l = att::tr_read<att::v_rd_off(3, KS, 0)>(vbV), v3h = att::tr_read<att::v_rd_off(3, KS, 1)>(vbV); \
        asm volatile("s_waitcnt lgkmcnt(0)" ::: "memory"); SBAR(); \
        const bf16x8 af = PKLH(fl, fh), ab = PKLH(bl, bh), b0 = PKLH(v0l, v0h), b1 = PKLH(v1l, v1h), b2 = PKLH(v2l, v2h), b3 = PKLH(v3l, v3h); \
        accF[0] = __builtin_amdgcn_mfma_f32_32x32x16_bf16(af, b0, accF[0], 0, 0, 0); accB[0] = __builtin_amdgcn_mfma_f32_32x32x16_bf16(ab, b0, accB[0], 0, 0, 0); \
        accF[1] = __builtin_amdgcn_mfma_f32_32x32x16_bf16(af, b1, accF[1], 0, 0, 0); accB[1] = __builtin_amdgcn_mfma_f32_32x32x16_bf16(ab, b1, accB[1], 0, 0, 0); \
        accF[2] = __builtin_amdgcn_mfma_f32_32x32x16_bf16(af, b2, accF[2], 0, 0, 0); accB[2] = __builtin_amdgcn_mfma_f32_32x32x16_bf16(ab, b2, accB[2], 0, 0, 0); \
        accF[3] = __builtin_amdgcn_mfma_f32_32x32x16_bf16(af, b3, accF[3], 0, 0, 0); accB[3] = __builtin_amdgcn_mfma_f32_32x32x16_bf16(ab, b3, accB[3], 0, 0, 0); } while (0)
        KVSTEP(0); KVSTEP(1); KVSTEP(2); KVSTEP(3);
#undef KVSTEP
    }
    float* RKV = (float*)(ws + WS_RKV) + ((size_t)(c * 4 + h) * 2) * RET_ST;
    const int r32 = lane & 31, hi = lane >> 5;
#pragma unroll
    for (int r = 0; r < 16; ++r) { const int d = dblk * 32 + att::crow(r, hi);
#pragma unroll
        for (int eb = 0; eb < 4; ++eb) { const int e = eh * 128 + eb * 32 + r32; RKV[(size_t)d * 256 + e] = accF[eb][r]; RKV[RET_ST + (size_t)d * 256 + e] = accB[eb][r]; } }
    __syncthreads();
}
__device__ __forceinline__ void phase_scan(const Ctx& F, int l, bool do_rope) {
    CParams& P = *F.p; unsigned char* ws = P.ws;
    float* RKV = (float*)(ws + WS_RKV); bf16_t* RS = (bf16_t*)(ws + WS_RS);
    for (int it = F.bid; it < 2304; it += F.G) {
        const bool lat = it < 256; const int q = lat ? it : it - 256; const int combo = q >> 4, slab = q & 15;
        const int dir = combo & 1, h = (combo >> 1) & 3, sb = combo >> 3; const size_t e0 = (size_t)slab * 2048 + F.tid * 4;
        const float cd = __expf(128.0f * log_sigmoid_(P.in[dir ? I_RDB : I_RDF][l * 4 + h]));
        if (lat) {
            f32x4 s = *(const f32x4*)(P.in[dir ? I_SRB : I_SRF] + (((size_t)sb * 4 + l) * 4 + h) * RET_ST + e0);
            for (int t = 0; t < 32; ++t) { const int n = dir ? 31 - t : t; const size_t base = ((size_t)((32 + sb * 32 + n) * 4 + h) * 2 + dir) * RET_ST + e0;
                u32x2 w; w.x = cvt_pk_bf16(s[0], s[1]); w.y = cvt_pk_bf16(s[2], s[3]); *(u32x2*)(RS + base) = w;
                s = s * cd + *(const f32x4*)(RKV + base); }
        } else {
            f32x4 s = {0.f, 0.f, 0.f, 0.f};
#pragma unroll
            for (int t = 0; t < 2; ++t) { const int n = dir ? 1 - t : t; const size_t base = ((size_t)((sb * 2 + n) * 4 + h) * 2 + dir) * RET_ST + e0;
                u32x2 w; w.x = cvt_pk_bf16(s[0], s[1]); w.y = cvt_pk_bf16(s[2], s[3]); *(u32x2*)(RS + base) = w;
                s = s * cd + *(const f32x4*)(RKV + base); }
            *(f32x4*)(P.out + (dir ? O_NRB : O_NRF) + (((size_t)sb * 4 + l) * 4 + h) * RET_ST + e0) = s;
        }
    }
    bf16_t* CQ = (bf16_t*)(ws + WS_CQ);
    const int gw = F.bid * NWAVES + F.wave, NGW = F.G * NWAVES, lane = F.lane;
    if (do_rope) for (int r = NCTX + gw; r < NTOK; r += NGW) {
        const int n = (r - NCTX) & 4095, prow = n >> 6, pcol = n & 63; const RopeCS t64 = rope_cs64(lane & 31, prow, pcol);
        unsigned uu[4];
#pragma unroll
        for (int j = 0; j < 4; ++j) uu[j] = *((const unsigned*)(CQ + (size_t)r * 1536 + ((lane >> 5) + 2 * j) * 192 + 128) + (lane & 31));
#pragma unroll
        for (int j = 0; j < 4; ++j) { float y0 = bf_lo(uu[j]), y1 = bf_hi(uu[j]); rope64(y0, y1, t64); *((unsigned*)(CQ + (size_t)r * 1536 + ((lane >> 5) + 2 * j) * 192 + 128) + (lane & 31)) = cvt_pk_bf16(y0, y1); }
    }
}
__device__ __forceinline__ void ret_out_unit(const Ctx& F, int l, int u) {
    CParams& P = *F.p; unsigned char* ws = P.ws;
    const int c = u >> 2, h = u & 3, row0 = c * 128, tid = F.tid, lane = F.lane, w = F.wave, r32 = lane & 31, hi = lane >> 5;
    const bf16_t* PROJ = (const bf16_t*)(ws + WS_PROJ); const bf16_t* RS = (const bf16_t*)(ws + WS_RS) + ((size_t)(c * 4 + h) * 2) * RET_ST;
    const float lgf2 = log_sigmoid_(P.in[I_RDF][l * 4 + h]) * 1.4426950408889634f, lgb2 = log_sigmoid_(P.in[I_RDB][l * 4 + h]) * 1.4426950408889634f;
    LAS char* lds = (LAS char*)F.lds;
    const int qblk = w & 3, eh = w >> 2, qi = qblk * 32 + r32;
    const int ldsb = (int)(uintptr_t)lds;
    const bf16_t* Qw = PROJ + (size_t)(row0 + qi) * NPROJ + C_BQ + h * 128 + hi * 8;
#pragma nounroll
    for (int jt = 0; jt < 2; ++jt) {
        const int sr = tid >> 4, sc = (tid & 15) * 8;
        const bf16_t* ksrc = PROJ + (size_t)(row0 + jt * 64) * NPROJ + C_BK + h * 128;
        *(LAS bf16x8*)(lds + jt * 16384 + KSWZ(sr, sc * 2)) = *reinterpret_cast<const bf16x8*>(ksrc + (size_t)sr * NPROJ + sc);
        *(LAS bf16x8*)(lds + jt * 16384 + KSWZ(32 + sr, sc * 2)) = *reinterpret_cast<const bf16x8*>(ksrc + (size_t)(32 + sr) * NPROJ + sc);
#pragma nounroll
        for (int e2 = 0; e2 < 2; ++e2) stage_vtile<0>(lds + 32768 + (jt * 2 + e2) * 16384, PROJ + (size_t)(row0 + jt * 64) * NPROJ + C_BV + h * 256 + e2 * 128, NPROJ, tid, 0.f, 0);
    }
    __syncthreads();
    f32x16 o[4] = {};
    {
        bf16x8 qr[8];
#pragma unroll
        for (int d0 = 0; d0 < 8; ++d0) qr[d0] = *reinterpret_cast<const bf16x8*>(Qw + d0 * 16);
#pragma nounroll
        for (int jt = 0; jt < 2; ++jt) {
            f32x16 p0, p1; att::qkt<128>(p0, p1, lds + jt * 16384, lds, qr, r32, hi);
#pragma unroll
            for (int r = 0; r < 16; ++r) {
                const int j0 = jt * 64 + att::crow(r, hi), j1 = j0 + 32; const int d0 = qi - j0, d1 = qi - j1;
                const float w0 = d0 > 0 ? __builtin_amdgcn_exp2f(lgf2 * (float)d0) : (d0 < 0 ? __builtin_amdgcn_exp2f(lgb2 * (float)(-d0)) : 2.0f);
                const float w1 = d1 > 0 ? __builtin_amdgcn_exp2f(lgf2 * (float)d1) : (d1 < 0 ? __builtin_amdgcn_exp2f(lgb2 * (float)(-d1)) : 2.0f);
                p0[r] *= w0; p1[r] *= w1; }
            bf16x8 pa0, pa1, pa2, pa3; att::p_to_frags(p0, p1, pa0, pa1, pa2, pa3);
            att::pv_d0(o, ldsb + 32768 + (jt * 2 + eh) * 16384 + att::v_rd_base(lane), pa0, pa1, pa2, pa3);
        }
    }
    __syncthreads();
#pragma nounroll
    for (int t = 0; t < 8; ++t) stage_vtile<0>(lds + t * 16384, RS + (size_t)(t >> 2) * RET_ST + (size_t)(((t >> 1) & 1) * 64) * 256 + (t & 1) * 128, 256, tid, 0.f, 0);
    __syncthreads();
    {
        const float ff = __builtin_amdgcn_exp2f(lgf2 * (float)(qi + 1)), fb = __builtin_amdgcn_exp2f(lgb2 * (float)(128 - qi));
#pragma nounroll
        for (int sd = 0; sd < 4; ++sd) { const float f = (sd >> 1) ? fb : ff; const int dt = sd & 1; bf16x8 pa[4];
#pragma unroll
            for (int k = 0; k < 4; ++k) { const u32x4 q4 = *reinterpret_cast<const u32x4*>(Qw + (dt * 4 + k) * 16); u32x4 s4;
                s4.x = cvt_pk_bf16(bf_lo(q4.x) * f, bf_hi(q4.x) * f); s4.y = cvt_pk_bf16(bf_lo(q4.y) * f, bf_hi(q4.y) * f); s4.z = cvt_pk_bf16(bf_lo(q4.z) * f, bf_hi(q4.z) * f); s4.w = cvt_pk_bf16(bf_lo(q4.w) * f, bf_hi(q4.w) * f);
                pa[k] = *reinterpret_cast<const bf16x8*>(&s4); }
            att::pv_d0(o, ldsb + (sd * 2 + eh) * 16384 + att::v_rd_base(lane), pa[0], pa[1], pa[2], pa[3]); }
    }
    LAS float* rsum = (LAS float*)(F.lds + LDS_RS_OFF);
    float ss[16];
#pragma unroll
    for (int r = 0; r < 16; ++r) { float s = 0.f;
#pragma unroll
        for (int d0 = 0; d0 < 4; ++d0) s += o[d0][r] * o[d0][r];
        s += swz_xor<1>(s); s += swz_xor<2>(s); s += swz_xor<4>(s); s += swz_xor<8>(s); s += swz_xor<16>(s); ss[r] = s; }
    if (r32 == 0) {
#pragma unroll
        for (int r = 0; r < 16; ++r) rsum[eh * 128 + qblk * 32 + att::crow(r, hi)] = ss[r]; }
    __syncthreads();
    const float* gn = P.in[I_RGN] + l * 1024 + h * 256; bf16_t* OB = (bf16_t*)(ws + WS_OABC + SZ_O1);
#pragma unroll
    for (int r = 0; r < 16; ++r) { const int i = qblk * 32 + att::crow(r, hi);
        const float rs = 1.0f / sqrtf((rsum[i] + rsum[128 + i]) * (1.0f / 256.0f) + EPS);
#pragma unroll
        for (int d0 = 0; d0 < 4; ++d0) { const int e = eh * 128 + d0 * 32 + r32;
            const float g = __uint_as_float((unsigned)PROJ[(size_t)(row0 + i) * NPROJ + C_BG + h * 256 + e] << 16);
            OB[(size_t)(row0 + i) * 1024 + h * 256 + e] = (bf16_t)(cvt_pk_bf16(o[d0][r] * rs * gn[e] * siluf_(g), 0.f) & 0xffffu); } }
    __syncthreads();
}

constexpr int NPH_L = 11, NPH = 2 + DEPTH * NPH_L;
__global__ void __launch_bounds__(NTHR, 2) mega(Params prm) {
    extern __shared__ __attribute__((aligned(16))) unsigned char lds_raw[];
    Ctx F; F.lds = (LAS unsigned char*)lds_raw; F.tid = threadIdx.x; F.lane = F.tid & 63; F.wave = __builtin_amdgcn_readfirstlane(F.tid >> 6); F.bid = blockIdx.x; F.G = gridDim.x; F.p = (CParams*)__builtin_amdgcn_kernarg_segment_ptr();
    unsigned char* ws = F.p->ws;
    for (int u = F.tid; u < 128; u += NTHR) ((LAS unsigned*)(F.lds + LDSCTL_OFF))[u] = 0u;
    __syncthreads();
    const int lo = F.p->ph_lo, hi = F.p->ph_hi; const bool multi = (hi - lo) > 1;
    XcdBarrier bar; bar.bar = (unsigned*)(ws + WS_CTL); bar.x = 0; bar.st = nullptr;
    if (multi) bar = xcd_barrier_post((unsigned*)(ws + WS_CTL), (volatile LAS unsigned*)(F.lds + LDSCTL_OFF + 32));
#ifndef SUB_MASK
#define SUB_MASK 15
#endif
#ifndef PH_MASK
#define PH_MASK 0xFFFF
#endif
#ifndef DUP_MASK
#define DUP_MASK 0
#endif
#define REPS(bit) ((DUP_MASK & (bit)) ? 2 : 1)
#define IN(k) (lo <= (k) && (k) < hi)
#define RELANE() do { int l_; asm volatile("v_mbcnt_lo_u32_b32 %0, -1, 0\n\tv_mbcnt_hi_u32_b32 %0, -1, %0" : "=v"(l_)); F.lane = l_; F.tid = F.wave * 64 + l_; } while (0)
#define FRESH() do { int l_; asm volatile("v_mbcnt_lo_u32_b32 %0, -1, 0\n\tv_mbcnt_hi_u32_b32 %0, -1, %0" : "=v"(l_)); F.lane = l_; F.tid = F.wave * 64 + l_; CParams* kp_ = (CParams*)__builtin_amdgcn_kernarg_segment_ptr(); asm volatile("" : "+s"(kp_)); F.p = kp_; } while (0)
#define SEAM(k) do { if (IN(k) && IN((k) + 1)) xcd_barrier(bar, F.tid == 0); } while (0)
    float* X = F.p->out;
    const float* MOD = (const float*)(ws + WS_MOD);
    bf16_t* H = (bf16_t*)(ws + WS_H); bf16_t* PROJ = (bf16_t*)(ws + WS_PROJ);
    float* PART = (float*)(ws + WS_PART);

    if ((PH_MASK & 1) && IN(0)) _Pragma("nounroll") for (int rp = 0; rp < REPS(1); ++rp) { FRESH(); phase_prologue(F); SEAM(0); }
    if ((PH_MASK & 2) && IN(1)) { FRESH(); norm_phase(F, F.p->in[I_XP], F.p->in[I_XS], nullptr, nullptr, X, H, nullptr, 0, nullptr, MOD, 2048, 0, F.p->in[I_GPMIX]); SEAM(1); }

    for (int l = 0; l < DEPTH; ++l) {
        const int pb = 2 + l * NPH_L; const float* MODL = MOD + (size_t)l * 3 * 12288;
        if ((PH_MASK & 4) && IN(pb + 0)) _Pragma("nounroll") for (int rp = 0; rp < REPS(4); ++rp) { FRESH();
            pg8::EpiBf16<0> E{PROJ, NPROJ, 0};
            pg8::gemm_phase<pg8::EpiBf16<0>, NTOK, NPROJ, DM, DM, DM, 1, false, 0, 0>(F.lds, F.tid, H, ws + WS_WIN + l * SZ_WIN, F.G, F.bid, E);
            SEAM(pb + 0);
        }
        if ((PH_MASK & 8) && IN(pb + 1)) _Pragma("nounroll") for (int rp = 0; rp < REPS(8); ++rp) { FRESH(); if (REPS(8) == 2 && rp == 0) phase_postproj<true>(F, l); else phase_postproj<false>(F, l); SEAM(pb + 1); }
        if ((PH_MASK & 16) && IN(pb + 2)) _Pragma("nounroll") for (int rp = 0; rp < REPS(16); ++rp) { FRESH();
            if (SUB_MASK & 1) { pg8::EpiBf16<0> E{(bf16_t*)(ws + WS_CQ), 1536, 0};
              pg8::gemm_phase<pg8::EpiBf16<0>, NTOK, 1536, NPROJ, 512, 512, 1, false, 0, 0>(F.lds, F.tid, PROJ + C_CQL, ws + WS_WUQ + l * SZ_WUQ, F.G, F.bid, E); }
            if (SUB_MASK & 2) { FRESH(); pg8::EpiBf16<0> E{(bf16_t*)(ws + WS_KVUP), 2048, 0};
              pg8::gemm_phase<pg8::EpiBf16<0>, NALL, 2048, 256, 256, 256, 1, false, 0, 0>(F.lds, F.tid, ws + WS_CKV, ws + WS_WUKV + l * SZ_WUKV, F.G, F.G - 1 - F.bid, E); }
            if (SUB_MASK & 4) { FRESH(); for (int u = F.bid; u < 384; u += F.G) { RELANE(); ret_kv_unit(F, l, u); } }
            FRESH();
            if (SUB_MASK & 8) for (int u = F.bid; u < 384; u += F.G) {
                RELANE(); int row0, kv0, seq, h;
                if (u < 256) { const int b = u >> 7; h = (u >> 4) & 7; row0 = NCTX + b * 4096 + (u & 15) * 256; kv0 = NCTX + b * KVL; seq = KVL; }
                else { const int s = (u - 256) >> 3; h = (u - 256) & 7; row0 = s * 256; kv0 = s * 256; seq = 256; }
                att::attn_body<128, NPROJ, 256, 256, 1024>(PROJ + (size_t)row0 * NPROJ + C_AQ + h * 128, (const bf16_t*)(ws + WS_KA) + (size_t)kv0 * 256 + (h >> 2) * 128, nullptr,
                    (const bf16_t*)(ws + WS_VA) + (size_t)kv0 * 256 + (h >> 2) * 128, (bf16_t*)(ws + WS_OABC) + (size_t)row0 * 1024 + h * 128, seq, (LAS char*)F.lds, F.tid);
            }
            SEAM(pb + 2);
        }
        if ((PH_MASK & 32) && IN(pb + 3)) _Pragma("nounroll") for (int rp = 0; rp < REPS(32); ++rp) { FRESH(); phase_scan(F, l, rp == 0); SEAM(pb + 3); }
        if ((PH_MASK & 64) && IN(pb + 4)) _Pragma("nounroll") for (int rp = 0; rp < REPS(64); ++rp) { FRESH();
            FRESH();
            if (SUB_MASK & 2) for (int u = (F.bid + F.G / 2) % F.G; u < 384; u += F.G) {
                RELANE(); int row0, kv0, seq, h;
                if (u < 256) { const int b = u >> 7; h = (u >> 4) & 7; row0 = NCTX + b * 4096 + (u & 15) * 256; kv0 = NCTX + b * KVL; seq = KVL; }
                else { const int s = (u - 256) >> 3; h = (u - 256) & 7; row0 = s * 256; kv0 = s * 256; seq = 256; }
                att::attn_simple<192, 1536, 2048, 2048, 1024>((const bf16_t*)(ws + WS_CQ) + (size_t)row0 * 1536 + h * 192, (const bf16_t*)(ws + WS_KVUP) + (size_t)kv0 * 2048 + h * 256,
                    (const bf16_t*)(ws + WS_KROPE) + (size_t)kv0 * 64, (const bf16_t*)(ws + WS_KVUP) + (size_t)kv0 * 2048 + h * 256 + 128,
                    (bf16_t*)(ws + WS_OABC + 2 * SZ_O1) + (size_t)row0 * 1024 + h * 128, seq, (LAS char*)F.lds, F.tid);
            }
            FRESH();
            if (SUB_MASK & 4) for (int u = (F.bid + F.G / 2) % F.G; u < 384; u += F.G) { RELANE(); ret_out_unit(F, l, u); }
            SEAM(pb + 4);
        }
        if ((PH_MASK & 128) && IN(pb + 5)) _Pragma("nounroll") for (int rp = 0; rp < REPS(128); ++rp) { FRESH();
            pg8::EpiBranch E{PROJ + C_GATE, NPROJ, PART, (bf16_t*)(ws + WS_MERGED)};
            pg8::gemm_phase<pg8::EpiBranch, NTOK, DM, 1024, 1024, 1024, 3, true, SZ_O1, SZ_WBR1>(F.lds, F.tid, ws + WS_OABC, ws + WS_WBR + (size_t)l * 3 * SZ_WBR1, F.G, F.bid, E);
            SEAM(pb + 5);
        }
        if ((PH_MASK & 256) && IN(pb + 6)) _Pragma("nounroll") for (int rp = 0; rp < REPS(256); ++rp) { FRESH();
            pg8::EpiBf16<0> E{(bf16_t*)PART, DM, (size_t)NTOK * DM};
            pg8::gemm_phase<pg8::EpiBf16<0>, NTOK, DM, DM, DM, 1024, 2, false, 2048, 2048>(F.lds, F.tid, ws + WS_MERGED, ws + WS_WOUT + l * SZ_WOUT, F.G, F.bid, E);
            SEAM(pb + 6);
        }
        if ((PH_MASK & 512) && IN(pb + 7)) _Pragma("nounroll") for (int rp = 0; rp < REPS(512); ++rp) { FRESH();
            norm_phase(F, X, X + (size_t)NCTX * DM, (const bf16_t*)PART, (const bf16_t*)PART + (size_t)NTOK * DM, (REPS(512) == 2 && rp == 0) ? (float*)PROJ : X, (REPS(512) == 2 && rp == 0) ? (bf16_t*)(ws + WS_PROJ + SZ_PART1) : H, MODL, 4096, F.p->in[I_GPOMIX] + l * DM, MODL, 8192, 6144, F.p->in[I_GPMLP] + l * DM);
            SEAM(pb + 7);
        }
        if ((PH_MASK & 1024) && IN(pb + 8)) _Pragma("nounroll") for (int rp = 0; rp < REPS(1024); ++rp) { FRESH();
            pg8::EpiBf16<1> E{PROJ, DFF, 0};
            pg8::gemm_phase<pg8::EpiBf16<1>, NTOK, DFF, DM, DM, DM, 1, false, 0, 0>(F.lds, F.tid, H, ws + WS_WUP + l * SZ_WUP, F.G, F.bid, E);
            SEAM(pb + 8);
        }
        if ((PH_MASK & 2048) && IN(pb + 9)) _Pragma("nounroll") for (int rp = 0; rp < REPS(2048); ++rp) { FRESH();
            pg8::EpiBf16<0> E{(bf16_t*)PART, DM, (size_t)NTOK * DM};
            pg8::gemm_phase<pg8::EpiBf16<0>, NTOK, DM, DFF, DFF, 4096, 2, false, 8192, 8192>(F.lds, F.tid, PROJ, ws + WS_WDN + l * SZ_WUP, F.G, F.bid, E);
            SEAM(pb + 9);
        }
        if ((PH_MASK & 4096) && IN(pb + 10)) _Pragma("nounroll") for (int rp = 0; rp < REPS(4096); ++rp) { FRESH();
            const bool more = (l + 1 < DEPTH);
            norm_phase(F, X, X + (size_t)NCTX * DM, (const bf16_t*)PART, (const bf16_t*)PART + (size_t)NTOK * DM, (REPS(4096) == 2 && rp == 0) ? (float*)PROJ : X, (REPS(4096) == 2 && rp == 0) ? (bf16_t*)(ws + WS_PROJ + SZ_PART1) : H, MODL, 10240, F.p->in[I_GPOMLP] + l * DM,
                       MODL + 3 * 12288, 2048, 0, more ? F.p->in[I_GPMIX] + (l + 1) * DM : nullptr);
            SEAM(pb + 10);
        }
    }
#undef IN
#undef SEAM
}

#ifndef MK_MULTI
#define MK_MULTI 0
#endif
extern "C" void kernel_launch(void* const* d_in, const int* in_sizes, int n_in, void* d_out, int out_size, void* d_ws, size_t ws_size, hipStream_t stream) {
    static int grid = 0;
    if (grid == 0) {
        if (n_in != 32 || out_size != (int)O_END || ws_size < WS_END) { fprintf(stderr, "kernel_launch: unexpected shapes: n_in %d out %d ws %zu (need %zu)\n", n_in, out_size, ws_size, (size_t)WS_END); grid = -1; return; }
        int dev = 0, cus = 0, per_cu = 0;
        if (hipGetDevice(&dev) != hipSuccess || hipDeviceGetAttribute(&cus, hipDeviceAttributeMultiprocessorCount, dev) != hipSuccess) { grid = -1; return; }
        if (hipFuncSetAttribute((const void*)mega, hipFuncAttributeMaxDynamicSharedMemorySize, LDS_BYTES) != hipSuccess) { fprintf(stderr, "kernel_launch: hipFuncSetAttribute failed\n"); grid = -1; return; }
        if (hipOccupancyMaxActiveBlocksPerMultiprocessor(&per_cu, (const void*)mega, NTHR, LDS_BYTES) != hipSuccess || per_cu < 1) fprintf(stderr, "kernel_launch: occupancy query says %d\n", per_cu);
        (void)hipGetLastError();
        grid = cus;
    }
    if (grid < 0) return;
    (void)hipMemsetAsync((char*)d_ws + WS_CTL, 0, CTL_BYTES, stream);
    Params p{};
    for (int i = 0; i < 32; ++i) p.in[i] = (const float*)d_in[i];
    p.out = (float*)d_out; p.ws = (unsigned char*)d_ws;
#if MK_MULTI
    for (int k = 0; k < NPH; ++k) { p.ph_lo = k; p.ph_hi = k + 1; hipLaunchKernelGGL(mega, dim3(grid), dim3(NTHR), LDS_BYTES, stream, p); }
#else
    p.ph_lo = 0; p.ph_hi = NPH;
    hipLaunchKernelGGL(mega, dim3(grid), dim3(NTHR), LDS_BYTES, stream, p);
#endif
    const hipError_t le = hipPeekAtLastError();
    if (le != hipSuccess) fprintf(stderr, "kernel_launch: launch failed: %s\n", hipGetErrorName(le));
}
```

Baseline: 9.962 ms.

## Pad activation/weight strides, use DMA attention, bf16 branch scratch, per-layer weight conversion

Pads the leading dimensions of the weight and activation buffers by 64 elements to avoid channel and bank conflicts in the GEMMs. Replaces the attention kernels with a new triple-buffered version that loads K/V directly into LDS via global_load_lds. The branch-merge epilogue now keeps its partial sums in bf16 instead of f32 and batches its loads. Weight transposition/conversion is split per layer, with later layers converted inside the branch GEMM phase instead of all up front. Together these cut memory traffic and the prologue's serial cost, but reduce the precision of the partial sums and add complexity.

Result: no change. 9.774 ms (-1.9%).

```diff
diff --git a/kernel.hip b/kernel.hip
--- a/kernel.hip
+++ b/kernel.hip
@@ -15,6 +15,8 @@
 
 constexpr int DM = 2048, NCTX = 4096, NLAT = 8192, NTOK = 12288, DEPTH = 4, DFF = 8192;
 constexpr int NPROJ = 11776;
+constexpr int PADE = 64;
+constexpr int LDP = NPROJ + PADE, LDH = DM + PADE, LDU = DFF + PADE, LDO = 1024 + PADE, LDCQ = 1536 + PADE, LDKV = 2048 + PADE;
 constexpr int C_AQ = 0, C_AK = 1024, C_AV = 1280, C_BQ = 1536, C_BK = 2048, C_BV = 2560, C_BG = 3584, C_CQL = 4608, C_CKV = 5120, C_CKR = 5376, C_GATE = 5632;
 constexpr int NALL = 13312;
 constexpr int KVL = 4608;
@@ -24,30 +26,30 @@
 constexpr size_t WS_CTL = 0, CTL_BYTES = 1u << 20;
 constexpr size_t WS_MOD = CTL_BYTES;
 constexpr size_t WS_WIN = 2u << 20;
-constexpr size_t SZ_WIN = (size_t)NPROJ * DM * 2;
+constexpr size_t SZ_WIN = (size_t)NPROJ * LDH * 2;
 constexpr size_t WS_WUQ = WS_WIN + 4 * SZ_WIN;
 constexpr size_t SZ_WUQ = (size_t)1536 * 512 * 2;
 constexpr size_t WS_WUKV = WS_WUQ + 4 * SZ_WUQ;
 constexpr size_t SZ_WUKV = (size_t)2048 * 256 * 2;
 constexpr size_t WS_WBR = WS_WUKV + 4 * SZ_WUKV;
-constexpr size_t SZ_WBR1 = (size_t)2048 * 1024 * 2;
+constexpr size_t SZ_WBR1 = (size_t)2048 * LDO * 2;
 constexpr size_t WS_WOUT = WS_WBR + 12 * SZ_WBR1;
-constexpr size_t SZ_WOUT = (size_t)2048 * 2048 * 2;
+constexpr size_t SZ_WOUT = (size_t)2048 * LDH * 2;
 constexpr size_t WS_WUP = WS_WOUT + 4 * SZ_WOUT;
-constexpr size_t SZ_WUP = (size_t)8192 * 2048 * 2;
+constexpr size_t SZ_WUP = (size_t)8192 * LDH * 2, SZ_WDN = (size_t)2048 * LDU * 2;
 constexpr size_t WS_WDN = WS_WUP + 4 * SZ_WUP;
-constexpr size_t WS_H = WS_WDN + 4 * SZ_WUP;
-constexpr size_t WS_PROJ = WS_H + (size_t)NTOK * DM * 2;
-constexpr size_t WS_KA = WS_PROJ + (size_t)NTOK * NPROJ * 2;
+constexpr size_t WS_H = WS_WDN + 4 * SZ_WDN;
+constexpr size_t WS_PROJ = WS_H + (size_t)NTOK * LDH * 2;
+constexpr size_t WS_KA = WS_PROJ + (size_t)NTOK * LDP * 2;
 constexpr size_t WS_VA = WS_KA + (size_t)NALL * 256 * 2;
 constexpr size_t WS_CKV = WS_VA + (size_t)NALL * 256 * 2;
 constexpr size_t WS_KROPE = WS_CKV + (size_t)NALL * 256 * 2;
 constexpr size_t WS_CQ = WS_KROPE + (size_t)NALL * 64 * 2;
-constexpr size_t WS_KVUP = WS_CQ + (size_t)NTOK * 1536 * 2;
-constexpr size_t WS_OABC = WS_KVUP + (size_t)NALL * 2048 * 2;
-constexpr size_t SZ_O1 = (size_t)NTOK * 1024 * 2;
+constexpr size_t WS_KVUP = WS_CQ + (size_t)NTOK * LDCQ * 2;
+constexpr size_t WS_OABC = WS_KVUP + (size_t)NALL * LDKV * 2;
+constexpr size_t SZ_O1 = (size_t)NTOK * LDO * 2;
 constexpr size_t WS_MERGED = WS_OABC + 3 * SZ_O1;
-constexpr size_t WS_PART = WS_MERGED + (size_t)NTOK * DM * 2;
+constexpr size_t WS_PART = WS_MERGED + (size_t)NTOK * LDH * 2;
 constexpr size_t SZ_PART1 = (size_t)NTOK * DM * 4;
 constexpr size_t WS_END = WS_PART + 2 * SZ_PART1;
 constexpr size_t RET_ST = 32768;
@@ -58,6 +60,7 @@
 constexpr int LDS_BYTES = 147456;
 constexpr int LDSCTL_OFF = 131072;
 constexpr int LDS_RS_OFF = 131072 + 1024;
+constexpr int LDS_WSCR_OFF = 131072 + 2048;
 
 __device__ __forceinline__ unsigned cvt_pk_bf16(float lo, float hi) { unsigned r; asm volatile("v_cvt_pk_bf16_f32 %0, %1, %2" : "=v"(r) : "v"(lo), "v"(hi)); return r; }
 __device__ __forceinline__ float bf_lo(unsigned u) { return __uint_as_float(u << 16); }
@@ -191,24 +194,32 @@
 struct EpiBranch {
     static constexpr bool PERM = true;
     const bf16_t* gates; int ldg;
-    float* scr; bf16_t* O;
+    bf16_t* scr; bf16_t* O;
     __device__ __forceinline__ void operator()(const f32x4 (&acc)[2][2][4][2], const Unit& u, int wr, int wc, int fr, int fq) const {
         const int row0 = u.pm * BM + wr * 64 + fr; const int col0 = u.pn * BM + wc * 32 + 8 * fq;
 #pragma unroll
         for (int ai = 0; ai < 2; ++ai)
 #pragma unroll
-            for (int m = 0; m < 4; ++m) { const size_t row = (size_t)(row0 + ai * HALF + m * 16);
-#pragma unroll
-                for (int bj = 0; bj < 2; ++bj) { const int col = col0 + bj * HALF;
-                    const u32x4 g = *(const u32x4*)(gates + row * ldg + (size_t)u.z * 2048 + col);
-                    f32x4 v0 = acc[ai][bj][m][0], v1 = acc[ai][bj][m][1];
-                    v0[0] *= sigmoidf_(bf_lo(g.x)); v0[1] *= sigmoidf_(bf_hi(g.x)); v0[2] *= sigmoidf_(bf_lo(g.y)); v0[3] *= sigmoidf_(bf_hi(g.y));
-                    v1[0] *= sigmoidf_(bf_lo(g.z)); v1[1] *= sigmoidf_(bf_hi(g.z)); v1[2] *= sigmoidf_(bf_lo(g.w)); v1[3] *= sigmoidf_(bf_hi(g.w));
-                    float* sp = scr + row * 2048 + col;
-                    if (u.z != 0) { v0 += *(const f32x4*)sp; v1 += *(const f32x4*)(sp + 4); }
-                    if (u.z != 2) { *(f32x4*)sp = v0; *(f32x4*)(sp + 4) = v1; }
-                    else { u32x4 w; w.x = cvt_pk_bf16(v0[0], v0[1]); w.y = cvt_pk_bf16(v0[2], v0[3]); w.z = cvt_pk_bf16(v1[0], v1[1]); w.w = cvt_pk_bf16(v1[2], v1[3]);
-                        *(u32x4*)(O + row * 2048 + col) = w; } } }
+            for (int mp = 0; mp < 2; ++mp) {
+                u32x4 g[2][2], s[2][2];
+#pragma unroll
+                for (int mm = 0; mm < 2; ++mm)
+#pragma unroll
+                    for (int bj = 0; bj < 2; ++bj) { const size_t row = (size_t)(row0 + ai * HALF + (mp * 2 + mm) * 16); const int col = col0 + bj * HALF;
+                        g[mm][bj] = *(const u32x4*)(gates + row * ldg + (size_t)u.z * 2048 + col);
+                        if (u.z != 0) s[mm][bj] = *(const u32x4*)(scr + row * 2048 + col); }
+#pragma unroll
+                for (int mm = 0; mm < 2; ++mm)
+#pragma unroll
+                    for (int bj = 0; bj < 2; ++bj) { const int m = mp * 2 + mm; const size_t row = (size_t)(row0 + ai * HALF + m * 16); const int col = col0 + bj * HALF;
+                        const u32x4 gg = g[mm][bj]; f32x4 v0 = acc[ai][bj][m][0], v1 = acc[ai][bj][m][1];
+                        v0[0] *= sigmoidf_(bf_lo(gg.x)); v0[1] *= sigmoidf_(bf_hi(gg.x)); v0[2] *= sigmoidf_(bf_lo(gg.y)); v0[3] *= sigmoidf_(bf_hi(gg.y));
+                        v1[0] *= sigmoidf_(bf_lo(gg.z)); v1[1] *= sigmoidf_(bf_hi(gg.z)); v1[2] *= sigmoidf_(bf_lo(gg.w)); v1[3] *= sigmoidf_(bf_hi(gg.w));
+                        if (u.z != 0) { const u32x4 ss = s[mm][bj]; v0[0] += bf_lo(ss.x); v0[1] += bf_hi(ss.x); v0[2] += bf_lo(ss.y); v0[3] += bf_hi(ss.y);
+                            v1[0] += bf_lo(ss.z); v1[1] += bf_hi(ss.z); v1[2] += bf_lo(ss.w); v1[3] += bf_hi(ss.w); }
+                        u32x4 w; w.x = cvt_pk_bf16(v0[0], v0[1]); w.y = cvt_pk_bf16(v0[2], v0[3]); w.z = cvt_pk_bf16(v1[0], v1[1]); w.w = cvt_pk_bf16(v1[2], v1[3]);
+                        if (u.z != 2) *(u32x4*)(scr + row * 2048 + col) = w; else *(u32x4*)(O + row * LDH + col) = w; }
+            }
     }
 };
 
@@ -510,6 +521,93 @@
 #undef SLOAD
 #undef SWRITE
 }
+#define RSWZ(row, colB) ((row) * 128 + ((colB) ^ ((((row) >> 1) & 7) << 4)))
+template <int DQK>
+__device__ __forceinline__ void qkt_dma(f32x16& p0, f32x16& p1, const LAS char* Ks, const LAS char* Rs, const bf16x8* qr, int r32, int hi) {
+    p0 = f32x16{}; p1 = f32x16{};
+#pragma unroll
+    for (int d0 = 0; d0 < 8; ++d0) { const int cb = (d0 * 16 + hi * 8) * 2;
+        const bf16x8 b0 = *reinterpret_cast<const LAS bf16x8*>(Ks + KSWZ(r32, cb));
+        const bf16x8 b1 = *reinterpret_cast<const LAS bf16x8*>(Ks + KSWZ(32 + r32, cb));
+        p0 = __builtin_amdgcn_mfma_f32_32x32x16_bf16(b0, qr[d0], p0, 0, 0, 0);
+        p1 = __builtin_amdgcn_mfma_f32_32x32x16_bf16(b1, qr[d0], p1, 0, 0, 0); }
+    if constexpr (DQK == 192) {
+#pragma unroll
+        for (int d0 = 0; d0 < 4; ++d0) { const int cb = (d0 * 16 + hi * 8) * 2;
+            const bf16x8 b0 = *reinterpret_cast<const LAS bf16x8*>(Rs + RSWZ(r32, cb));
+            const bf16x8 b1 = *reinterpret_cast<const LAS bf16x8*>(Rs + RSWZ(32 + r32, cb));
+            p0 = __builtin_amdgcn_mfma_f32_32x32x16_bf16(b0, qr[8 + d0], p0, 0, 0, 0);
+            p1 = __builtin_amdgcn_mfma_f32_32x32x16_bf16(b1, qr[8 + d0], p1, 0, 0, 0); }
+    }
+}
+template <int DQK, int LDQ, int LDK, int LDV, int LDO>
+__device__ __forceinline__ void attn_dma(const bf16_t* __restrict__ Qb, const bf16_t* __restrict__ Kh, const bf16_t* __restrict__ Rh, const bf16_t* __restrict__ Vh,
+                                         bf16_t* __restrict__ Ob, int seq, LAS char* lds, LAS float* wscr, const int tid) {
+    constexpr int ND = DQK / 16, KOFF = 0, VOFF = 3 * SHM_T, ROFF = 6 * SHM_T;
+    const int wid = __builtin_amdgcn_readfirstlane(tid >> 6), lane = tid & 63, r32 = lane & 31, hi = lane >> 5;
+    LAS float* li_l = wscr + wid * 64; LAS float* al_l = li_l + 32;
+    float m_reg = -1e30f, l_reg = 0; f32x16 o[4] = {}; bf16x8 qr[ND];
+    const bf16_t* Qw = Qb + (long)(wid * QBLK + r32) * LDQ + hi * 8;
+#pragma unroll
+    for (int d0 = 0; d0 < ND; ++d0) qr[d0] = *reinterpret_cast<const bf16x8*>(Qw + d0 * 16);
+    unsigned voK[2], voV[2], voR;
+#pragma unroll
+    for (int i = 0; i < 2; ++i) { const int B = i * 8192 + wid * 1024 + lane * 16;
+        { const int row = B >> 8, colB = (B & 255) ^ ((row & 7) << 4); voK[i] = (unsigned)(row * LDK * 2 + colB); }
+        { const int sub = B >> 9, kk = (sub >> 2) * 8 + ((B & 511) >> 6), c = (sub & 3) * 32 + ((B & 63) >> 1); const int k = (kk & ~0xC) | ((kk & 4) << 1) | ((kk & 8) >> 1);
+          voV[i] = (unsigned)((k * LDV + c) * 2); } }
+    { const int B = wid * 1024 + lane * 16, row = B >> 7, colB = (B & 127) ^ (((row >> 1) & 7) << 4); voR = (unsigned)(row * 128 + colB); }
+    const int vb0 = (int)(uintptr_t)lds + VOFF + v_rd_base(lane);
+    const int NT = seq / KVBLK;
+#define GLDS(gp, lp) __builtin_amdgcn_global_load_lds((const unsigned*)(gp), (LAS unsigned*)(lp), 16, 0, 0)
+#define ISSUE(t, b) do { const char* kg_ = (const char*)Kh + (size_t)(t) * (KVBLK * LDK * 2); const char* vg_ = (const char*)Vh + (size_t)(t) * (KVBLK * LDV * 2); \
+    LAS char* kl_ = lds + KOFF + (b) * SHM_T + wid * 1024; LAS char* vl_ = lds + VOFF + (b) * SHM_T + wid * 1024; \
+    GLDS(kg_ + voK[0], kl_); GLDS(kg_ + voK[1], kl_ + 8192); GLDS(vg_ + voV[0], vl_); GLDS(vg_ + voV[1], vl_ + 8192); \
+    if constexpr (DQK == 192) GLDS((const char*)Rh + (size_t)(t) * (KVBLK * 128) + voR, lds + ROFF + (b) * 8192 + wid * 1024); } while (0)
+#define WAITV(n) asm volatile("s_waitcnt vmcnt(" #n ")" ::: "memory")
+#define BARX() do { asm volatile("s_waitcnt lgkmcnt(0)" ::: "memory"); __builtin_amdgcn_s_barrier(); asm volatile("" ::: "memory"); SBAR(); } while (0)
+#define RESC(a) do { if (__any((a) < 1.f)) { if (hi == 0) al_l[r32] = (a); asm volatile("s_waitcnt lgkmcnt(0)" ::: "memory"); \
+    _Pragma("unroll") for (int d = 0; d < 4; ++d) _Pragma("unroll") for (int r = 0; r < 16; ++r) o[d][r] *= al_l[crow(r, hi)]; } } while (0)
+    f32x16 pA0, pA1, pB0, pB1; float mnA, mnB, alA, alB; bf16x8 pa0, pa1, pa2, pa3;
+    ISSUE(0, 0); ISSUE(1, 1); if (2 < NT) ISSUE(2, 2);
+    if (2 < NT) { if constexpr (DQK == 192) WAITV(10); else WAITV(8); } else { if constexpr (DQK == 192) WAITV(5); else WAITV(4); }
+    BARX();
+    qkt_dma<DQK>(pA0, pA1, lds + KOFF, lds + ROFF, qr, r32, hi); partialSM<DQK>(pA0, pA1, m_reg, mnA, alA);
+    if (2 < NT) { if constexpr (DQK == 192) WAITV(5); else WAITV(4); } else WAITV(0);
+    BARX();
+    int bp = 0, bc = 1;
+#define STEP(j, C0, C1, mnC, alC, P0, P1, alP) do { \
+    SBAR(); qkt_dma<DQK>(C0, C1, lds + KOFF + bc * SHM_T, lds + ROFF + bc * 8192, qr, r32, hi); \
+    finishSM(P0, P1, alP, l_reg, pa0, pa1, pa2, pa3); SBAR(); \
+    pv_d0(o, vb0 + bp * SHM_T, pa0, pa1, pa2, pa3); partialSM<DQK>(C0, C1, m_reg, mnC, alC); \
+    WAITV(0); BARX(); \
+    if ((j) + 2 < NT) ISSUE((j) + 2, bp); \
+    RESC(alC); \
+    bp = bc; bc = (bc == 2) ? 0 : bc + 1; } while (0)
+    for (int j = 1; j + 1 < NT; j += 2) {
+        STEP(j, pB0, pB1, mnB, alB, pA0, pA1, alA);
+        STEP(j + 1, pA0, pA1, mnA, alA, pB0, pB1, alB);
+    }
+    STEP(NT - 1, pB0, pB1, mnB, alB, pA0, pA1, alA);
+    finishSM(pB0, pB1, alB, l_reg, pa0, pa1, pa2, pa3); SBAR();
+    pv_d0(o, vb0 + bp * SHM_T, pa0, pa1, pa2, pa3);
+    if (hi == 0) li_l[r32] = l_reg; asm volatile("s_waitcnt lgkmcnt(0)" ::: "memory");
+    float rli[16];
+#pragma unroll
+    for (int r = 0; r < 16; ++r) rli[r] = __builtin_amdgcn_rcpf(li_l[crow(r, hi)]);
+    bf16_t* Ow = Ob + (long)(wid * QBLK) * LDO;
+#pragma unroll
+    for (int r = 0; r < 16; ++r) { const int orow = crow(r, hi);
+#pragma unroll
+        for (int d0 = 0; d0 < 4; ++d0) Ow[(long)orow * LDO + d0 * 32 + r32] = (bf16_t)(cvt_pk_bf16(o[d0][r] * rli[r], 0.f) & 0xffffu); }
+    BARX();
+#undef GLDS
+#undef ISSUE
+#undef WAITV
+#undef BARX
+#undef RESC
+#undef STEP
+}
 }
 
 struct Params {
@@ -527,20 +625,37 @@
     CParams* p;
 };
 
-__device__ __forceinline__ void transpose_item(const float* W, int K, int N, bf16_t* WT, int n_shift_from, int n_shift, LAS float* scr, int item, int lane) {
-    const int nblk = N / 32, kb = item / nblk, nb = item - kb * nblk, k0 = 64 * kb, n0 = 32 * nb;
-#pragma unroll 8
-    for (int i = 0; i < 32; ++i) { const int kk = 2 * i + (lane >> 5); scr[kk * 33 + (lane & 31)] = W[(size_t)(k0 + kk) * N + n0 + (lane & 31)]; }
+struct TItem { const float* W; bf16_t* WT; int K, N, ldw, shift_from, shift; };
+__device__ __forceinline__ void ti_load(f32x4 (&v)[8], const TItem& t, int item, int lane) {
+    const int nblk = t.N / 32, kb = item / nblk, nb = item - kb * nblk, k0 = 64 * kb, n0 = 32 * nb;
+    const float* p = t.W + (size_t)(k0 + (lane >> 3)) * t.N + n0 + (lane & 7) * 4;
+#pragma unroll
+    for (int i = 0; i < 8; ++i) v[i] = *(const f32x4*)(p + (size_t)(8 * i) * t.N);
+}
+__device__ __forceinline__ void ti_store(const f32x4 (&v)[8], const TItem& t, int item, int lane, LAS float* scr) {
+    const int nblk = t.N / 32, kb = item / nblk, nb = item - kb * nblk, k0 = 64 * kb, n0 = 32 * nb;
+#pragma unroll
+    for (int i = 0; i < 8; ++i) { LAS float* s = scr + (8 * i + (lane >> 3)) * 33 + (lane & 7) * 4; s[0] = v[i][0]; s[1] = v[i][1]; s[2] = v[i][2]; s[3] = v[i][3]; }
     LDS_WAIT(); asm volatile("" ::: "memory");
-    const int c = lane & 7; const int r0 = n0 + (n0 >= n_shift_from ? n_shift : 0);
+    const int c = lane & 7; const int r0 = n0 + (n0 >= t.shift_from ? t.shift : 0);
 #pragma unroll
     for (int j = 0; j < 4; ++j) { const int n = (lane >> 3) + 8 * j; const LAS float* s = scr + (8 * c) * 33 + n;
         u32x4 o; o.x = cvt_pk_bf16(s[0 * 33], s[1 * 33]); o.y = cvt_pk_bf16(s[2 * 33], s[3 * 33]); o.z = cvt_pk_bf16(s[4 * 33], s[5 * 33]); o.w = cvt_pk_bf16(s[6 * 33], s[7 * 33]);
-        *(u32x4*)(WT + (size_t)(r0 + n) * K + k0 + 8 * c) = o; }
+        *(u32x4*)(t.WT + (size_t)(r0 + n) * t.ldw + k0 + 8 * c) = o; }
     LDS_WAIT(); asm volatile("" ::: "memory");
 }
-__device__ __forceinline__ void phase_prologue(const Ctx& F) {
-    CParams& P = *F.p; unsigned char* ws = P.ws;
+__device__ __forceinline__ TItem ti_decode(CParams& P, unsigned char* ws, int l, int& r) {
+    constexpr int I_IN = 32 * 362, I_UQ = 8 * 48, I_UKV = 4 * 64, I_BR = 16 * 64, I_OUT = 32 * 64, I_UP = 32 * 256;
+    if (r < I_IN) return TItem{P.in[I_WIN] + (size_t)l * 2048 * 11584, (bf16_t*)(ws + WS_WIN + l * SZ_WIN), 2048, 11584, LDH, 5440, 192}; r -= I_IN;
+    if (r < I_UQ) return TItem{P.in[I_WUQ] + (size_t)l * 512 * 1536, (bf16_t*)(ws + WS_WUQ + l * SZ_WUQ), 512, 1536, 512, 1 << 30, 0}; r -= I_UQ;
+    if (r < I_UKV) return TItem{P.in[I_WUKV] + (size_t)l * 256 * 2048, (bf16_t*)(ws + WS_WUKV + l * SZ_WUKV), 256, 2048, 256, 1 << 30, 0}; r -= I_UKV;
+    if (r < 3 * I_BR) { const int z = r / I_BR; r -= z * I_BR; return TItem{P.in[I_WBA + z] + (size_t)l * 1024 * 2048, (bf16_t*)(ws + WS_WBR + (l * 3 + z) * SZ_WBR1), 1024, 2048, LDO, 1 << 30, 0}; } r -= 3 * I_BR;
+    if (r < I_OUT) return TItem{P.in[I_WOUT] + (size_t)l * 2048 * 2048, (bf16_t*)(ws + WS_WOUT + l * SZ_WOUT), 2048, 2048, LDH, 1 << 30, 0}; r -= I_OUT;
+    if (r < I_UP) return TItem{P.in[I_WUP] + (size_t)l * 2048 * 8192, (bf16_t*)(ws + WS_WUP + l * SZ_WUP), 2048, 8192, LDH, 1 << 30, 0}; r -= I_UP;
+    return TItem{P.in[I_WDN] + (size_t)l * 8192 * 2048, (bf16_t*)(ws + WS_WDN + l * SZ_WDN), 8192, 2048, LDU, 1 << 30, 0};
+}
+__device__ __forceinline__ void convert_layer(const Ctx& F, const int l, const int b0, const int nb) {
+    CParams& P = *F.p; unsigned char* ws = P.ws; const int bi = F.bid - b0;
     {
         LAS float* sv = (LAS float*)F.lds;
         LAS float* red = (LAS float*)(F.lds + 32768);
@@ -548,8 +663,7 @@
         __syncthreads();
         float* MOD = (float*)(ws + WS_MOD);
         const int c4 = F.tid & 15, kq = F.tid >> 4;
-        for (int it = F.bid; it < 4 * 192; it += F.G) {
-            const int l = it / 192, cg = it - l * 192;
+        for (int cg = bi; cg < 192; cg += nb) {
             const float* w = P.in[I_WMOD] + (size_t)l * 2048 * 12288 + cg * 64 + c4 * 4;
             f32x4 a0 = {0, 0, 0, 0}, a1 = a0, a2 = a0;
 #pragma unroll 8
@@ -567,19 +681,19 @@
     }
     {
         LAS float* scr = (LAS float*)(F.lds + F.wave * 16384);
-        const int gw = F.bid * NWAVES + F.wave, NGW = F.G * NWAVES;
-        constexpr int I_IN = 32 * 362, I_UQ = 8 * 48, I_UKV = 4 * 64, I_BR = 16 * 64, I_OUT = 32 * 64, I_UP = 32 * 256, I_DN = 128 * 64;
-        constexpr int PER_L = I_IN + I_UQ + I_UKV + 3 * I_BR + I_OUT + I_UP + I_DN;
-        for (int it = gw; it < 4 * PER_L; it += NGW) {
-            const int l = it / PER_L; int r = it - l * PER_L;
-            if (r < I_IN) { transpose_item(P.in[I_WIN] + (size_t)l * 2048 * 11584, 2048, 11584, (bf16_t*)(ws + WS_WIN + l * SZ_WIN), 5440, 192, scr, r, F.lane); continue; } r -= I_IN;
-            if (r < I_UQ) { transpose_item(P.in[I_WUQ] + (size_t)l * 512 * 1536, 512, 1536, (bf16_t*)(ws + WS_WUQ + l * SZ_WUQ), 1 << 30, 0, scr, r, F.lane); continue; } r -= I_UQ;
-            if (r < I_UKV) { transpose_item(P.in[I_WUKV] + (size_t)l * 256 * 2048, 256, 2048, (bf16_t*)(ws + WS_WUKV + l * SZ_WUKV), 1 << 30, 0, scr, r, F.lane); continue; } r -= I_UKV;
-            if (r < 3 * I_BR) { const int z = r / I_BR; r -= z * I_BR; transpose_item(P.in[I_WBA + z] + (size_t)l * 1024 * 2048, 1024, 2048, (bf16_t*)(ws + WS_WBR + (l * 3 + z) * SZ_WBR1), 1 << 30, 0, scr, r, F.lane); continue; } r -= 3 * I_BR;
-            if (r < I_OUT) { transpose_item(P.in[I_WOUT] + (size_t)l * 2048 * 2048, 2048, 2048, (bf16_t*)(ws + WS_WOUT + l * SZ_WOUT), 1 << 30, 0, scr, r, F.lane); continue; } r -= I_OUT;
-            if (r < I_UP) { transpose_item(P.in[I_WUP] + (size_t)l * 2048 * 8192, 2048, 8192, (bf16_t*)(ws + WS_WUP + l * SZ_WUP), 1 << 30, 0, scr, r, F.lane); continue; } r -= I_UP;
-            transpose_item(P.in[I_WDN] + (size_t)l * 8192 * 2048, 8192, 2048, (bf16_t*)(ws + WS_WDN + l * SZ_WUP), 1 << 30, 0, scr, r, F.lane);
-        }
+        const int gw = bi * NWAVES + F.wave, NGW = nb * NWAVES;
+        constexpr int PER_L = 32 * 362 + 8 * 48 + 4 * 64 + 3 * 16 * 64 + 32 * 64 + 32 * 256 + 128 * 64;
+        f32x4 va[8], vb[8], vc[8];
+#define TI_LOAD(buf, itx) do { if ((itx) < PER_L) { int r_ = (itx); const TItem t_ = ti_decode(P, ws, l, r_); ti_load(buf, t_, r_, F.lane); } } while (0)
+#define TI_STORE(buf, itx) do { if ((itx) < PER_L) { int r_ = (itx); const TItem t_ = ti_decode(P, ws, l, r_); ti_store(buf, t_, r_, F.lane, scr); } } while (0)
+        TI_LOAD(va, gw); TI_LOAD(vb, gw + NGW);
+        for (int it = gw; it < PER_L; it += 3 * NGW) {
+            TI_LOAD(vc, it + 2 * NGW); TI_STORE(va, it);
+            TI_LOAD(va, it + 3 * NGW); TI_STORE(vb, it + NGW);
+            TI_LOAD(vb, it + 4 * NGW); TI_STORE(vc, it + 2 * NGW);
+        }
+#undef TI_LOAD
+#undef TI_STORE
     }
 }
 
@@ -615,7 +729,7 @@
                 const f32x4 sc = *(const f32x4*)(modB + (size_t)v * 12288 + scale_off + c), sh = *(const f32x4*)(modB + (size_t)v * 12288 + shift_off + c);
                 const f32x4 h = (x[j] * rs * gb) * (sc + 1.0f) + sh;
                 u32x2 w; w.x = cvt_pk_bf16(h[0], h[1]); w.y = cvt_pk_bf16(h[2], h[3]);
-                *(u32x2*)(H + (size_t)r * DM + c) = w; }
+                *(u32x2*)(H + (size_t)r * LDH + c) = w; }
         }
     }
 }
@@ -657,13 +771,13 @@
     const f32x2 qn = *(const f32x2*)(P.in[I_AQN] + l * 128 + 2 * lane), kn = *(const f32x2*)(P.in[I_AKN] + l * 128 + 2 * lane);
     const f32x4 mq0 = *(const f32x4*)(P.in[I_MQN] + l * 512 + 8 * lane), mq1 = *(const f32x4*)(P.in[I_MQN] + l * 512 + 8 * lane + 4), mkv = *(const f32x4*)(P.in[I_MKVN] + l * 256 + 4 * lane);
     PPRow cur, nxt;
-    if (gw < NTOK) pp_load(cur, (const unsigned*)(PROJ + (size_t)gw * NPROJ), lane);
+    if (gw < NTOK) pp_load(cur, (const unsigned*)(PROJ + (size_t)gw * LDP), lane);
     for (int r = gw; r < NTOK; r += NGW) {
-        if (r + NGW < NTOK) pp_load(nxt, (const unsigned*)(PROJ + (size_t)(r + NGW) * NPROJ), lane);
+        if (r + NGW < NTOK) pp_load(nxt, (const unsigned*)(PROJ + (size_t)(r + NGW) * LDP), lane);
         const bool lat = r >= NCTX; const int lr = r - NCTX, b = lr >> 12, n = lr & 4095, prow = n >> 6, pcol = n & 63;
         const int arow = lat ? NCTX + b * KVL + n : r;
         const int cb = r >> 8, cs = r & 255;
-        unsigned* P32 = DRY ? (unsigned*)((bf16_t*)(ws + WS_PART) + (size_t)r * 5632) : (unsigned*)(PROJ + (size_t)r * NPROJ);
+        unsigned* P32 = DRY ? (unsigned*)((bf16_t*)(ws + WS_PART) + (size_t)r * 5632) : (unsigned*)(PROJ + (size_t)r * LDP);
         RopeCS t128, t64;
         if (lat) { t128 = rope_cs128(lane, prow, pcol); t64 = rope_cs64(lane & 31, prow, pcol); }
         float y0[10], y1[10], ss[10];
@@ -741,11 +855,11 @@
     LAS char* lds = (LAS char*)F.lds;
 #pragma nounroll
     for (int jt = 0; jt < 2; ++jt) {
-        const bf16_t* ksrc = PROJ + (size_t)(row0 + jt * 64) * NPROJ + C_BK + h * 128;
-        stage_vtile<1>(lds + jt * 16384, ksrc, NPROJ, tid, lgf2, jt * 64);
-        stage_vtile<2>(lds + 32768 + jt * 16384, ksrc, NPROJ, tid, lgb2, jt * 64);
+        const bf16_t* ksrc = PROJ + (size_t)(row0 + jt * 64) * LDP + C_BK + h * 128;
+        stage_vtile<1>(lds + jt * 16384, ksrc, LDP, tid, lgf2, jt * 64);
+        stage_vtile<2>(lds + 32768 + jt * 16384, ksrc, LDP, tid, lgb2, jt * 64);
 #pragma nounroll
-        for (int eh = 0; eh < 2; ++eh) stage_vtile<0>(lds + 65536 + (jt * 2 + eh) * 16384, PROJ + (size_t)(row0 + jt * 64) * NPROJ + C_BV + h * 256 + eh * 128, NPROJ, tid, 0.f, 0);
+        for (int eh = 0; eh < 2; ++eh) stage_vtile<0>(lds + 65536 + (jt * 2 + eh) * 16384, PROJ + (size_t)(row0 + jt * 64) * LDP + C_BV + h * 256 + eh * 128, LDP, tid, 0.f, 0);
     }
     __syncthreads();
     const int dblk = w & 3, eh = w >> 2;
@@ -801,9 +915,9 @@
         const int n = (r - NCTX) & 4095, prow = n >> 6, pcol = n & 63; const RopeCS t64 = rope_cs64(lane & 31, prow, pcol);
         unsigned uu[4];
 #pragma unroll
-        for (int j = 0; j < 4; ++j) uu[j] = *((const unsigned*)(CQ + (size_t)r * 1536 + ((lane >> 5) + 2 * j) * 192 + 128) + (lane & 31));
-#pragma unroll
-        for (int j = 0; j < 4; ++j) { float y0 = bf_lo(uu[j]), y1 = bf_hi(uu[j]); rope64(y0, y1, t64); *((unsigned*)(CQ + (size_t)r * 1536 + ((lane >> 5) + 2 * j) * 192 + 128) + (lane & 31)) = cvt_pk_bf16(y0, y1); }
+        for (int j = 0; j < 4; ++j) uu[j] = *((const unsigned*)(CQ + (size_t)r * LDCQ + ((lane >> 5) + 2 * j) * 192 + 128) + (lane & 31));
+#pragma unroll
+        for (int j = 0; j < 4; ++j) { float y0 = bf_lo(uu[j]), y1 = bf_hi(uu[j]); rope64(y0, y1, t64); *((unsigned*)(CQ + (size_t)r * LDCQ + ((lane >> 5) + 2 * j) * 192 + 128) + (lane & 31)) = cvt_pk_bf16(y0, y1); }
     }
 }
 __device__ __forceinline__ void ret_out_unit(const Ctx& F, int l, int u) {
@@ -814,15 +928,15 @@
     LAS char* lds = (LAS char*)F.lds;
     const int qblk = w & 3, eh = w >> 2, qi = qblk * 32 + r32;
     const int ldsb = (int)(uintptr_t)lds;
-    const bf16_t* Qw = PROJ + (size_t)(row0 + qi) * NPROJ + C_BQ + h * 128 + hi * 8;
+    const bf16_t* Qw = PROJ + (size_t)(row0 + qi) * LDP + C_BQ + h * 128 + hi * 8;
 #pragma nounroll
     for (int jt = 0; jt < 2; ++jt) {
         const int sr = tid >> 4, sc = (tid & 15) * 8;
-        const bf16_t* ksrc = PROJ + (size_t)(row0 + jt * 64) * NPROJ + C_BK + h * 128;
-        *(LAS bf16x8*)(lds + jt * 16384 + KSWZ(sr, sc * 2)) = *reinterpret_cast<const bf16x8*>(ksrc + (size_t)sr * NPROJ + sc);
-        *(LAS bf16x8*)(lds + jt * 16384 + KSWZ(32 + sr, sc * 2)) = *reinterpret_cast<const bf16x8*>(ksrc + (size_t)(32 + sr) * NPROJ + sc);
+        const bf16_t* ksrc = PROJ + (size_t)(row0 + jt * 64) * LDP + C_BK + h * 128;
+        *(LAS bf16x8*)(lds + jt * 16384 + KSWZ(sr, sc * 2)) = *reinterpret_cast<const bf16x8*>(ksrc + (size_t)sr * LDP + sc);
+        *(LAS bf16x8*)(lds + jt * 16384 + KSWZ(32 + sr, sc * 2)) = *reinterpret_cast<const bf16x8*>(ksrc + (size_t)(32 + sr) * LDP + sc);
 #pragma nounroll
-        for (int e2 = 0; e2 < 2; ++e2) stage_vtile<0>(lds + 32768 + (jt * 2 + e2) * 16384, PROJ + (size_t)(row0 + jt * 64) * NPROJ + C_BV + h * 256 + e2 * 128, NPROJ, tid, 0.f, 0);
+        for (int e2 = 0; e2 < 2; ++e2) stage_vtile<0>(lds + 32768 + (jt * 2 + e2) * 16384, PROJ + (size_t)(row0 + jt * 64) * LDP + C_BV + h * 256 + e2 * 128, LDP, tid, 0.f, 0);
     }
     __syncthreads();
     f32x16 o[4] = {};
@@ -874,8 +988,8 @@
         const float rs = 1.0f / sqrtf((rsum[i] + rsum[128 + i]) * (1.0f / 256.0f) + EPS);
 #pragma unroll
         for (int d0 = 0; d0 < 4; ++d0) { const int e = eh * 128 + d0 * 32 + r32;
-            const float g = __uint_as_float((unsigned)PROJ[(size_t)(row0 + i) * NPROJ + C_BG + h * 256 + e] << 16);
-            OB[(size_t)(row0 + i) * 1024 + h * 256 + e] = (bf16_t)(cvt_pk_bf16(o[d0][r] * rs * gn[e] * siluf_(g), 0.f) & 0xffffu); } }
+            const float g = __uint_as_float((unsigned)PROJ[(size_t)(row0 + i) * LDP + C_BG + h * 256 + e] << 16);
+            OB[(size_t)(row0 + i) * LDO + h * 256 + e] = (bf16_t)(cvt_pk_bf16(o[d0][r] * rs * gn[e] * siluf_(g), 0.f) & 0xffffu); } }
     __syncthreads();
 }
 
@@ -908,21 +1022,21 @@
     bf16_t* H = (bf16_t*)(ws + WS_H); bf16_t* PROJ = (bf16_t*)(ws + WS_PROJ);
     float* PART = (float*)(ws + WS_PART);
 
-    if ((PH_MASK & 1) && IN(0)) _Pragma("nounroll") for (int rp = 0; rp < REPS(1); ++rp) { FRESH(); phase_prologue(F); SEAM(0); }
+    if ((PH_MASK & 1) && IN(0)) _Pragma("nounroll") for (int rp = 0; rp < REPS(1); ++rp) { FRESH(); convert_layer(F, 0, 0, F.G); SEAM(0); }
     if ((PH_MASK & 2) && IN(1)) { FRESH(); norm_phase(F, F.p->in[I_XP], F.p->in[I_XS], nullptr, nullptr, X, H, nullptr, 0, nullptr, MOD, 2048, 0, F.p->in[I_GPMIX]); SEAM(1); }
 
     for (int l = 0; l < DEPTH; ++l) {
         const int pb = 2 + l * NPH_L; const float* MODL = MOD + (size_t)l * 3 * 12288;
         if ((PH_MASK & 4) && IN(pb + 0)) _Pragma("nounroll") for (int rp = 0; rp < REPS(4); ++rp) { FRESH();
-            pg8::EpiBf16<0> E{PROJ, NPROJ, 0};
-            pg8::gemm_phase<pg8::EpiBf16<0>, NTOK, NPROJ, DM, DM, DM, 1, false, 0, 0>(F.lds, F.tid, H, ws + WS_WIN + l * SZ_WIN, F.G, F.bid, E);
+            pg8::EpiBf16<0> E{PROJ, LDP, 0};
+            pg8::gemm_phase<pg8::EpiBf16<0>, NTOK, NPROJ, LDH, LDH, DM, 1, false, 0, 0>(F.lds, F.tid, H, ws + WS_WIN + l * SZ_WIN, F.G, F.bid, E);
             SEAM(pb + 0);
         }
         if ((PH_MASK & 8) && IN(pb + 1)) _Pragma("nounroll") for (int rp = 0; rp < REPS(8); ++rp) { FRESH(); if (REPS(8) == 2 && rp == 0) phase_postproj<true>(F, l); else phase_postproj<false>(F, l); SEAM(pb + 1); }
         if ((PH_MASK & 16) && IN(pb + 2)) _Pragma("nounroll") for (int rp = 0; rp < REPS(16); ++rp) { FRESH();
-            if (SUB_MASK & 1) { pg8::EpiBf16<0> E{(bf16_t*)(ws + WS_CQ), 1536, 0};
-              pg8::gemm_phase<pg8::EpiBf16<0>, NTOK, 1536, NPROJ, 512, 512, 1, false, 0, 0>(F.lds, F.tid, PROJ + C_CQL, ws + WS_WUQ + l * SZ_WUQ, F.G, F.bid, E); }
-            if (SUB_MASK & 2) { FRESH(); pg8::EpiBf16<0> E{(bf16_t*)(ws + WS_KVUP), 2048, 0};
+            if (SUB_MASK & 1) { pg8::EpiBf16<0> E{(bf16_t*)(ws + WS_CQ), LDCQ, 0};
+              pg8::gemm_phase<pg8::EpiBf16<0>, NTOK, 1536, LDP, 512, 512, 1, false, 0, 0>(F.lds, F.tid, PROJ + C_CQL, ws + WS_WUQ + l * SZ_WUQ, F.G, F.bid, E); }
+            if (SUB_MASK & 2) { FRESH(); pg8::EpiBf16<0> E{(bf16_t*)(ws + WS_KVUP), LDKV, 0};
               pg8::gemm_phase<pg8::EpiBf16<0>, NALL, 2048, 256, 256, 256, 1, false, 0, 0>(F.lds, F.tid, ws + WS_CKV, ws + WS_WUKV + l * SZ_WUKV, F.G, F.G - 1 - F.bid, E); }
             if (SUB_MASK & 4) { FRESH(); for (int u = F.bid; u < 384; u += F.G) { RELANE(); ret_kv_unit(F, l, u); } }
             FRESH();
@@ -930,8 +1044,8 @@
                 RELANE(); int row0, kv0, seq, h;
                 if (u < 256) { const int b = u >> 7; h = (u >> 4) & 7; row0 = NCTX + b * 4096 + (u & 15) * 256; kv0 = NCTX + b * KVL; seq = KVL; }
                 else { const int s = (u - 256) >> 3; h = (u - 256) & 7; row0 = s * 256; kv0 = s * 256; seq = 256; }
-                att::attn_body<128, NPROJ, 256, 256, 1024>(PROJ + (size_t)row0 * NPROJ + C_AQ + h * 128, (const bf16_t*)(ws + WS_KA) + (size_t)kv0 * 256 + (h >> 2) * 128, nullptr,
-                    (const bf16_t*)(ws + WS_VA) + (size_t)kv0 * 256 + (h >> 2) * 128, (bf16_t*)(ws + WS_OABC) + (size_t)row0 * 1024 + h * 128, seq, (LAS char*)F.lds, F.tid);
+                att::attn_dma<128, LDP, 256, 256, LDO>(PROJ + (size_t)row0 * LDP + C_AQ + h * 128, (const bf16_t*)(ws + WS_KA) + (size_t)kv0 * 256 + (h >> 2) * 128, nullptr,
+                    (const bf16_t*)(ws + WS_VA) + (size_t)kv0 * 256 + (h >> 2) * 128, (bf16_t*)(ws + WS_OABC) + (size_t)row0 * LDO + h * 128, seq, (LAS char*)F.lds, (LAS float*)(F.lds + LDS_WSCR_OFF), F.tid);
             }
             SEAM(pb + 2);
         }
@@ -942,22 +1056,23 @@
                 RELANE(); int row0, kv0, seq, h;
                 if (u < 256) { const int b = u >> 7; h = (u >> 4) & 7; row0 = NCTX + b * 4096 + (u & 15) * 256; kv0 = NCTX + b * KVL; seq = KVL; }
                 else { const int s = (u - 256) >> 3; h = (u - 256) & 7; row0 = s * 256; kv0 = s * 256; seq = 256; }
-                att::attn_simple<192, 1536, 2048, 2048, 1024>((const bf16_t*)(ws + WS_CQ) + (size_t)row0 * 1536 + h * 192, (const bf16_t*)(ws + WS_KVUP) + (size_t)kv0 * 2048 + h * 256,
-                    (const bf16_t*)(ws + WS_KROPE) + (size_t)kv0 * 64, (const bf16_t*)(ws + WS_KVUP) + (size_t)kv0 * 2048 + h * 256 + 128,
-                    (bf16_t*)(ws + WS_OABC + 2 * SZ_O1) + (size_t)row0 * 1024 + h * 128, seq, (LAS char*)F.lds, F.tid);
+                att::attn_dma<192, LDCQ, LDKV, LDKV, LDO>((const bf16_t*)(ws + WS_CQ) + (size_t)row0 * LDCQ + h * 192, (const bf16_t*)(ws + WS_KVUP) + (size_t)kv0 * LDKV + h * 256,
+                    (const bf16_t*)(ws + WS_KROPE) + (size_t)kv0 * 64, (const bf16_t*)(ws + WS_KVUP) + (size_t)kv0 * LDKV + h * 256 + 128,
+                    (bf16_t*)(ws + WS_OABC + 2 * SZ_O1) + (size_t)row0 * LDO + h * 128, seq, (LAS char*)F.lds, (LAS float*)(F.lds + LDS_WSCR_OFF), F.tid);
             }
             FRESH();
             if (SUB_MASK & 4) for (int u = (F.bid + F.G / 2) % F.G; u < 384; u += F.G) { RELANE(); ret_out_unit(F, l, u); }
             SEAM(pb + 4);
         }
         if ((PH_MASK & 128) && IN(pb + 5)) _Pragma("nounroll") for (int rp = 0; rp < REPS(128); ++rp) { FRESH();
-            pg8::EpiBranch E{PROJ + C_GATE, NPROJ, PART, (bf16_t*)(ws + WS_MERGED)};
-            pg8::gemm_phase<pg8::EpiBranch, NTOK, DM, 1024, 1024, 1024, 3, true, SZ_O1, SZ_WBR1>(F.lds, F.tid, ws + WS_OABC, ws + WS_WBR + (size_t)l * 3 * SZ_WBR1, F.G, F.bid, E);
+            pg8::EpiBranch E{PROJ + C_GATE, LDP, (bf16_t*)PART, (bf16_t*)(ws + WS_MERGED)};
+            pg8::gemm_phase<pg8::EpiBranch, NTOK, DM, LDO, LDO, 1024, 3, true, SZ_O1, SZ_WBR1>(F.lds, F.tid, ws + WS_OABC, ws + WS_WBR + (size_t)l * 3 * SZ_WBR1, F.G, F.bid, E);
+            if (l + 1 < DEPTH && rp == 0) { FRESH(); const int first = (F.G > 192 && F.G < 384) ? 384 - F.G : 0; if (F.bid >= first) convert_layer(F, l + 1, first, F.G - first); }
             SEAM(pb + 5);
         }
         if ((PH_MASK & 256) && IN(pb + 6)) _Pragma("nounroll") for (int rp = 0; rp < REPS(256); ++rp) { FRESH();
             pg8::EpiBf16<0> E{(bf16_t*)PART, DM, (size_t)NTOK * DM};
-            pg8::gemm_phase<pg8::EpiBf16<0>, NTOK, DM, DM, DM, 1024, 2, false, 2048, 2048>(F.lds, F.tid, ws + WS_MERGED, ws + WS_WOUT + l * SZ_WOUT, F.G, F.bid, E);
+            pg8::gemm_phase<pg8::EpiBf16<0>, NTOK, DM, LDH, LDH, 1024, 2, false, 2048, 2048>(F.lds, F.tid, ws + WS_MERGED, ws + WS_WOUT + l * SZ_WOUT, F.G, F.bid, E);
             SEAM(pb + 6);
         }
         if ((PH_MASK & 512) && IN(pb + 7)) _Pragma("nounroll") for (int rp = 0; rp < REPS(512); ++rp) { FRESH();
@@ -965,13 +1080,13 @@
             SEAM(pb + 7);
         }
         if ((PH_MASK & 1024) && IN(pb + 8)) _Pragma("nounroll") for (int rp = 0; rp < REPS(1024); ++rp) { FRESH();
-            pg8::EpiBf16<1> E{PROJ, DFF, 0};
-            pg8::gemm_phase<pg8::EpiBf16<1>, NTOK, DFF, DM, DM, DM, 1, false, 0, 0>(F.lds, F.tid, H, ws + WS_WUP + l * SZ_WUP, F.G, F.bid, E);
+            pg8::EpiBf16<1> E{PROJ, LDU, 0};
+            pg8::gemm_phase<pg8::EpiBf16<1>, NTOK, DFF, LDH, LDH, DM, 1, false, 0, 0>(F.lds, F.tid, H, ws + WS_WUP + l * SZ_WUP, F.G, F.bid, E);
             SEAM(pb + 8);
         }
         if ((PH_MASK & 2048) && IN(pb + 9)) _Pragma("nounroll") for (int rp = 0; rp < REPS(2048); ++rp) { FRESH();
             pg8::EpiBf16<0> E{(bf16_t*)PART, DM, (size_t)NTOK * DM};
-            pg8::gemm_phase<pg8::EpiBf16<0>, NTOK, DM, DFF, DFF, 4096, 2, false, 8192, 8192>(F.lds, F.tid, PROJ, ws + WS_WDN + l * SZ_WUP, F.G, F.bid, E);
+            pg8::gemm_phase<pg8::EpiBf16<0>, NTOK, DM, LDU, LDU, 4096, 2, false, 8192, 8192>(F.lds, F.tid, PROJ, ws + WS_WDN + l * SZ_WDN, F.G, F.bid, E);
             SEAM(pb + 9);
         }
         if ((PH_MASK & 4096) && IN(pb + 10)) _Pragma("nounroll") for (int rp = 0; rp < REPS(4096); ++rp) { FRESH();
```
